# Kernel tuning notes

Hardware: AMD Instinct MI355X
Metric: run time of the kernel (lower is better)

## Reference

```python
"""One inference step of a hybrid decoder trunk (DEPTH layers) run for two request groups that share the same weights.

Each layer is post-norm with DeepNorm residual scaling. Two token mixers run in parallel on the same layer input x: A is an xLSTM mLSTM matrix memory and B is an HGRN2 gated linear recurrence with state expansion. Both read from ONE combined input projection whose columns are partitioned among all head groups and the two merge gates. Each branch is projected to D_MODEL, the branches are merged with per-channel sigmoid gates, and one output projection follows:
    x1 = LayerNorm(alpha * x + W_out(sig(g_a) * A(x) W_a + sig(g_b) * B(x) W_b))
    y  = LayerNorm(alpha * x1 + relu(x1 W_up)^2 W_down)

Inputs
  x_prompt       (BATCH, SEQ, D_MODEL)            new sequences, positions 0..SEQ-1
  x_sample       (DEC_BATCH, DEC_SEQ, D_MODEL)    new tokens at positions PAST_LEN..PAST_LEN+DEC_SEQ-1
  state_mlstm_C  (DEPTH, DEC_BATCH, ML_HEADS, ML_DK, ML_DV)  stabilised mLSTM matrix memory (true C = exp(m) * C)
  state_mlstm_n  (DEPTH, DEC_BATCH, ML_HEADS, ML_DK)         stabilised mLSTM normaliser
  state_mlstm_m  (DEPTH, DEC_BATCH, ML_HEADS)                mLSTM running-max stabiliser
  state_hgrn_S   (DEPTH, DEC_BATCH, HG_HEADS, HG_DK, HG_DV)  HGRN2 expanded state
  followed by the weights.

Output tuple
  (y_prompt (BATCH, SEQ, D_MODEL), y_sample (DEC_BATCH, DEC_SEQ, D_MODEL),
   new_C_prompt (DEPTH, BATCH, ML_HEADS, ML_DK, ML_DV), new_n_prompt (DEPTH, BATCH, ML_HEADS, ML_DK),
   new_m_prompt (DEPTH, BATCH, ML_HEADS), new_S_prompt (DEPTH, BATCH, HG_HEADS, HG_DK, HG_DV),
   new_C_sample (DEPTH, DEC_BATCH, ML_HEADS, ML_DK, ML_DV), new_n_sample (DEPTH, DEC_BATCH, ML_HEADS, ML_DK),
   new_m_sample (DEPTH, DEC_BATCH, ML_HEADS), new_S_sample (DEPTH, DEC_BATCH, HG_HEADS, HG_DK, HG_DV))
"""
import math
import jax, jax.numpy as jnp
from jax import lax

D_MODEL = 2048
BATCH = 4
SEQ = 2048
DEPTH = 1
DEC_BATCH = 128
DEC_SEQ = 8

ML_HEADS = 4
ML_DK = 256
ML_DV = 512
ML_QK = ML_HEADS * ML_DK
ML_V = ML_HEADS * ML_DV
HG_HEADS = 8
HG_DK = 128
HG_DV = 256
HG_K = HG_HEADS * HG_DK
HG_V = HG_HEADS * HG_DV
D_FF = 4 * D_MODEL
CHUNK = 64
LN_EPS = 1e-5
DEEPNORM_ALPHA = (2.0 * DEPTH) ** 0.25
DEEPNORM_BETA = (8.0 * DEPTH) ** -0.25
SPLITS = (ML_QK, ML_QK, ML_V, ML_HEADS, ML_HEADS, ML_V, HG_K, HG_K, HG_V, HG_V, D_MODEL, D_MODEL)
D_IN = sum(SPLITS)


def _layernorm(x, g, b):
    xf = x.astype(jnp.float32)
    mu = jnp.mean(xf, axis=-1, keepdims=True)
    var = jnp.mean(jnp.square(xf - mu), axis=-1, keepdims=True)
    return ((xf - mu) * lax.rsqrt(var + LN_EPS) * g.astype(jnp.float32) + b.astype(jnp.float32)).astype(x.dtype)


def _split_chunks(a, nc, L):
    a = a.reshape(a.shape[:2] + (nc, L) + a.shape[3:])
    return jnp.moveaxis(a, 2, 0)


def _merge_chunks(h):
    h = jnp.moveaxis(h, 0, 2)
    return h.reshape(h.shape[:2] + (h.shape[2] * h.shape[3],) + h.shape[4:])


def _mlstm(q, k, v, ig, lf, C0, n0, m0):
    """Stabilised mLSTM, exact per-token recurrence evaluated chunkwise.
    q, k (B,H,T,DK); v (B,H,T,DV); ig (log input gate), lf (log forget gate) (B,H,T);
    C0 (B,H,DK,DV), n0 (B,H,DK), m0 (B,H). All float32."""
    T = q.shape[2]
    L = math.gcd(T, CHUNK)
    nc = T // L
    causal = jnp.tril(jnp.ones((L, L), dtype=bool))

    def step(carry, xs):
        C, n, m = carry
        qc, kc, vc, igc, lfc = xs
        b = jnp.cumsum(lfc, axis=-1)
        logd = b[..., :, None] - b[..., None, :] + igc[..., None, :]
        logd = jnp.where(causal, logd, -jnp.inf)
        inter = b + m[..., None]
        m_t = jnp.maximum(inter, jnp.max(logd, axis=-1))
        d = jnp.exp(logd - m_t[..., None])
        w_inter = jnp.exp(inter - m_t)
        s = jnp.einsum('bhtk,bhsk->bhts', qc, kc) * d
        num = jnp.einsum('bhts,bhsv->bhtv', s, vc) + w_inter[..., None] * jnp.einsum('bhtk,bhkv->bhtv', qc, C)
        den = jnp.sum(s, axis=-1) + w_inter * jnp.einsum('bhtk,bhk->bht', qc, n)
        h = num / jnp.maximum(jnp.abs(den), jnp.exp(-m_t))[..., None]
        m_new = m_t[..., -1]
        w_end = jnp.exp(b[..., -1:] - b + igc - m_new[..., None])
        decay = jnp.exp(b[..., -1] + m - m_new)
        C_new = decay[..., None, None] * C + jnp.einsum('bhs,bhsk,bhsv->bhkv', w_end, kc, vc)
        n_new = decay[..., None] * n + jnp.einsum('bhs,bhsk->bhk', w_end, kc)
        return (C_new, n_new, m_new), h

    xs = (_split_chunks(q, nc, L), _split_chunks(k, nc, L), _split_chunks(v, nc, L),
          _split_chunks(ig, nc, L), _split_chunks(lf, nc, L))
    (C, n, m), h = lax.scan(step, (C0, n0, m0), xs)
    return _merge_chunks(h), C, n, m


def _hgrn2(q, lf, kin, i, S0):
    """HGRN2 recurrence S_t = diag(f_t) S_{t-1} + (1 - f_t) i_t^T, o_t = S_t^T q_t, chunkwise.
    q, lf (= log f), kin (= 1 - f) (B,H,T,DK); i (B,H,T,DV); S0 (B,H,DK,DV). All float32."""
    T = q.shape[2]
    L = math.gcd(T, CHUNK)
    nc = T // L
    causal = jnp.tril(jnp.ones((L, L), dtype=bool))

    def step(S, xs):
        qc, lfc, kc, ic = xs
        G = jnp.cumsum(lfc, axis=2)
        rel = G[:, :, :, None, :] - G[:, :, None, :, :]
        rel = jnp.where(causal[:, :, None], rel, -jnp.inf)
        a = jnp.sum(qc[:, :, :, None, :] * jnp.exp(rel) * kc[:, :, None, :, :], axis=-1)
        o = jnp.einsum('bhts,bhsv->bhtv', a, ic) + jnp.einsum('bhtk,bhkv->bhtv', qc * jnp.exp(G), S)
        G_end = G[:, :, -1]
        S_new = jnp.exp(G_end)[..., None] * S + jnp.einsum('bhsk,bhsv->bhkv', kc * jnp.exp(G_end[:, :, None] - G), ic)
        return S_new, o

    xs = (_split_chunks(q, nc, L), _split_chunks(lf, nc, L), _split_chunks(kin, nc, L), _split_chunks(i, nc, L))
    S, o = lax.scan(step, S0, xs)
    return _merge_chunks(o), S


def _heads(a, n_heads):
    B, T, _ = a.shape
    return a.reshape(B, T, n_heads, -1).transpose(0, 2, 1, 3).astype(jnp.float32)


def _unheads(h):
    B, H, T, D = h.shape
    return h.transpose(0, 2, 1, 3).reshape(B, T, H * D)


def _layer(x, C0, n0, m0, S0, lb, w_in, b_ig, b_fg, ml_norm_g, hg_norm_g,
           w_branch_a, w_branch_b, w_out, ln1_g, ln1_b, w_up, w_down, ln2_g, ln2_b):
    f32 = jnp.float32
    offs = []
    acc = 0
    for s in SPLITS[:-1]:
        acc += s
        offs.append(acc)
    proj = jnp.einsum('btd,de->bte', x, w_in)
    (ml_q, ml_k, ml_v, ml_i, ml_f, ml_o, hg_q, hg_f, hg_i, hg_g, gate_a, gate_b) = jnp.split(proj, offs, axis=-1)

    q = _heads(ml_q, ML_HEADS)
    k = _heads(ml_k, ML_HEADS) * (ML_DK ** -0.5)
    v = _heads(ml_v, ML_HEADS)
    ig = (ml_i.astype(f32) + b_ig.astype(f32)).transpose(0, 2, 1)
    lf = jax.nn.log_sigmoid(ml_f.astype(f32) + b_fg.astype(f32)).transpose(0, 2, 1)
    h, C, n, m = _mlstm(q, k, v, ig, lf, C0.astype(f32), n0.astype(f32), m0.astype(f32))
    mu = jnp.mean(h, axis=-1, keepdims=True)
    var = jnp.mean(jnp.square(h - mu), axis=-1, keepdims=True)
    h = _unheads((h - mu) * lax.rsqrt(var + LN_EPS)) * ml_norm_g.astype(f32)
    branch_a = (h * jax.nn.sigmoid(ml_o.astype(f32))).astype(x.dtype)

    hq = _heads(hg_q, HG_HEADS)
    lbh = lb.reshape(HG_HEADS, 1, HG_DK)
    f = lbh + (1.0 - lbh) * jax.nn.sigmoid(_heads(hg_f, HG_HEADS))
    o, S = _hgrn2(hq, jnp.log(f), 1.0 - f, _heads(hg_i, HG_HEADS), S0.astype(f32))
    o = o * lax.rsqrt(jnp.mean(jnp.square(o), axis=-1, keepdims=True) + LN_EPS)
    o = _unheads(o) * hg_norm_g.astype(f32)
    branch_b = (o * jax.nn.silu(hg_g.astype(f32))).astype(x.dtype)

    ya = jnp.einsum('btv,vd->btd', branch_a, w_branch_a)
    yb = jnp.einsum('btv,vd->btd', branch_b, w_branch_b)
    merged = jax.nn.sigmoid(gate_a) * ya + jax.nn.sigmoid(gate_b) * yb
    mix = jnp.einsum('btd,de->bte', merged, w_out)
    x1 = _layernorm(DEEPNORM_ALPHA * x + mix, ln1_g, ln1_b)

    hid = jnp.square(jax.nn.relu(jnp.einsum('btd,df->btf', x1, w_up)))
    ff = jnp.einsum('btf,fd->btd', hid, w_down)
    y = _layernorm(DEEPNORM_ALPHA * x1 + ff, ln2_g, ln2_b)
    dt = x.dtype
    return y, C.astype(dt), n.astype(dt), m.astype(dt), S.astype(dt)


def setup_inputs(seed: int = 0) -> dict:
    key = jax.random.key(seed)
    ks = jax.random.split(key, 24)
    f32 = jnp.float32

    def nrm(k, shape, s):
        return jax.random.normal(k, shape, f32) * s

    return {
        "x_prompt": nrm(ks[0], (BATCH, SEQ, D_MODEL), 1.0),
        "x_sample": nrm(ks[1], (DEC_BATCH, DEC_SEQ, D_MODEL), 1.0),
        "state_mlstm_C": nrm(ks[2], (DEPTH, DEC_BATCH, ML_HEADS, ML_DK, ML_DV), 1.0),
        "state_mlstm_n": nrm(ks[3], (DEPTH, DEC_BATCH, ML_HEADS, ML_DK), 1.0),
        "state_mlstm_m": jax.random.uniform(ks[4], (DEPTH, DEC_BATCH, ML_HEADS), f32, 0.0, 3.0),
        "state_hgrn_S": nrm(ks[5], (DEPTH, DEC_BATCH, HG_HEADS, HG_DK, HG_DV), 1.0),
        "hg_lb_logits": nrm(ks[6], (DEPTH + 1, HG_K), 0.1),
        "w_in": nrm(ks[7], (DEPTH, D_MODEL, D_IN), D_MODEL ** -0.5),
        "b_ig": nrm(ks[8], (DEPTH, ML_HEADS), 0.1),
        "b_fg": jnp.linspace(3.0, 6.0, ML_HEADS, dtype=f32)[None, :] + nrm(ks[9], (DEPTH, ML_HEADS), 0.1),
        "ml_norm_g": 1.0 + nrm(ks[10], (DEPTH, ML_V), 0.05),
        "hg_norm_g": 1.0 + nrm(ks[11], (DEPTH, HG_V), 0.05),
        "w_branch_a": nrm(ks[12], (DEPTH, ML_V, D_MODEL), ML_V ** -0.5),
        "w_branch_b": nrm(ks[13], (DEPTH, HG_V, D_MODEL), HG_V ** -0.5),
        "w_out": nrm(ks[14], (DEPTH, D_MODEL, D_MODEL), DEEPNORM_BETA * D_MODEL ** -0.5),
        "ln1_g": 1.0 + nrm(ks[15], (DEPTH, D_MODEL), 0.05),
        "ln1_b": nrm(ks[16], (DEPTH, D_MODEL), 0.02),
        "w_up": nrm(ks[17], (DEPTH, D_MODEL, D_FF), D_MODEL ** -0.5),
        "w_down": nrm(ks[18], (DEPTH, D_FF, D_MODEL), DEEPNORM_BETA * D_FF ** -0.5),
        "ln2_g": 1.0 + nrm(ks[19], (DEPTH, D_MODEL), 0.05),
        "ln2_b": nrm(ks[20], (DEPTH, D_MODEL), 0.02),
    }


def reference(x_prompt, x_sample, state_mlstm_C, state_mlstm_n, state_mlstm_m, state_hgrn_S,
              hg_lb_logits, w_in, b_ig, b_fg, ml_norm_g, hg_norm_g, w_branch_a, w_branch_b, w_out,
              ln1_g, ln1_b, w_up, w_down, ln2_g, ln2_b):
    dt = x_prompt.dtype
    lb_all = jnp.cumsum(jax.nn.softmax(hg_lb_logits.astype(jnp.float32), axis=0), axis=0)
    xp, xs = x_prompt, x_sample
    Cp_l, np_l, mp_l, Sp_l = [], [], [], []
    Cs_l, ns_l, ms_l, Ss_l = [], [], [], []
    for l in range(DEPTH):
        params = (lb_all[l], w_in[l], b_ig[l], b_fg[l], ml_norm_g[l], hg_norm_g[l],
                  w_branch_a[l], w_branch_b[l], w_out[l], ln1_g[l], ln1_b[l], w_up[l], w_down[l], ln2_g[l], ln2_b[l])
        C0 = jnp.zeros((BATCH, ML_HEADS, ML_DK, ML_DV), dt)
        n0 = jnp.zeros((BATCH, ML_HEADS, ML_DK), dt)
        m0 = jnp.zeros((BATCH, ML_HEADS), dt)
        S0 = jnp.zeros((BATCH, HG_HEADS, HG_DK, HG_DV), dt)
        xp, Cp, n_p, mp, Sp = _layer(xp, C0, n0, m0, S0, *params)
        xs, Cs, n_s, ms, Ss = _layer(xs, state_mlstm_C[l], state_mlstm_n[l], state_mlstm_m[l], state_hgrn_S[l], *params)
        Cp_l.append(Cp); np_l.append(n_p); mp_l.append(mp); Sp_l.append(Sp)
        Cs_l.append(Cs); ns_l.append(n_s); ms_l.append(ms); Ss_l.append(Ss)
    return (xp, xs,
            jnp.stack(Cp_l), jnp.stack(np_l), jnp.stack(mp_l), jnp.stack(Sp_l),
            jnp.stack(Cs_l), jnp.stack(ns_l), jnp.stack(ms_l), jnp.stack(Ss_l))
```

## Files before the change

### kernel.hip

```cpp
#include <hip/hip_runtime.h>
#include <hip/hip_cooperative_groups.h>
#include <cstdio>
#include <cstdint>
namespace cg = cooperative_groups;

#define LAS __attribute__((address_space(3)))
typedef unsigned short bf16_t;
typedef short bf16x8 __attribute__((ext_vector_type(8)));
typedef short bf16x4 __attribute__((ext_vector_type(4)));
typedef float f32x4 __attribute__((ext_vector_type(4)));
typedef float f32x2 __attribute__((ext_vector_type(2)));
typedef unsigned u32x4 __attribute__((ext_vector_type(4)));
typedef unsigned u32x2 __attribute__((ext_vector_type(2)));

constexpr int D = 2048, NTP = 8192, NTS = 1024, NT = 9216, DIN = 16392, NP = 16384, DFF = 8192;
constexpr int C_MLQ = 0, C_MLK = 1024, C_MLV = 2048, C_MLO = 4096, C_HGQ = 6144, C_HGF = 7168, C_HGI = 8192, C_HGG = 10240, C_GA = 12288, C_GB = 14336;
constexpr float LN_EPS = 1e-5f;
constexpr float ALPHA = 1.189207115002721f;
constexpr size_t O_Y = 0, O_CP = 18874368, O_NP = 20971520, O_MP = 20975616, O_SP = 20975632, O_CS = 22024208, O_NS = 89133072, O_MS = 89264144, O_SS = 89264656;
constexpr size_t WS_CTL = 0;
constexpr size_t WS_WIN = 4096;
constexpr size_t WS_WA = WS_WIN + (size_t)NP * D * 2;
constexpr size_t WS_WB = WS_WA + (size_t)D * D * 2;
constexpr size_t WS_WOUT = WS_WB + (size_t)D * D * 2;
constexpr size_t WS_WUP = WS_WOUT + (size_t)D * D * 2;
constexpr size_t WS_WDN = WS_WUP + (size_t)DFF * D * 2;
constexpr size_t WS_XB = WS_WDN + (size_t)DFF * D * 2;
constexpr size_t WS_GATES = WS_XB + (size_t)NT * D * 2;
constexpr size_t WS_DEN = WS_GATES + (size_t)NT * 8 * 4;
constexpr size_t WS_MT = WS_DEN + (size_t)NT * 4 * 4;
constexpr size_t WS_PROJ = WS_MT + (size_t)NT * 4 * 4;
constexpr size_t WS_HA = WS_PROJ + (size_t)NT * NP * 2;
constexpr size_t WS_OB = WS_HA + (size_t)NT * D * 4;
constexpr size_t WS_BRA = WS_OB + (size_t)NT * D * 4;
constexpr size_t WS_BRB = WS_BRA + (size_t)NT * D * 2;
constexpr size_t WS_MRG = WS_BRB + (size_t)NT * D * 2;
constexpr size_t WS_END = WS_MRG + (size_t)NT * D * 2;
constexpr size_t WS_TMP = WS_HA;
constexpr size_t WS_Z1 = WS_OB;
constexpr size_t WS_X1F = WS_PROJ;
constexpr size_t WS_X1B = WS_X1F + (size_t)NT * D * 4;
constexpr size_t WS_HID = WS_X1B + (size_t)NT * D * 2;
constexpr size_t WS_Z2 = WS_HA;
static_assert(WS_HID + (size_t)NT * DFF * 2 <= WS_HA, "overlay overflow");

constexpr int LDS_BYTES = 163840;

struct Params {
    const float *xp, *xs, *C0, *n0, *m0, *S0, *lbl, *w_in, *b_ig, *b_fg, *mlg, *hgg, *w_a, *w_b, *w_out, *ln1g, *ln1b, *w_up, *w_dn, *ln2g, *ln2b;
    float* out; unsigned char* ws;
    int ph_lo, ph_hi;
};

__device__ __forceinline__ unsigned pk2(float lo, float hi) { unsigned r; asm("v_cvt_pk_bf16_f32 %0, %1, %2" : "=v"(r) : "v"(lo), "v"(hi)); return r; }
__device__ __forceinline__ float bflo(unsigned u) { return __uint_as_float(u << 16); }
__device__ __forceinline__ float bfhi(unsigned u) { return __uint_as_float(u & 0xffff0000u); }
__device__ __forceinline__ float bf1(unsigned short b) { return __uint_as_float(((unsigned)b) << 16); }
__device__ __forceinline__ float sigmoidf_(float x) { return __builtin_amdgcn_rcpf(1.f + __expf(-x)); }
__device__ __forceinline__ float wave_sum(float v) {
#pragma unroll
    for (int o = 1; o < 64; o <<= 1) v += __shfl_xor(v, o);
    return v;
}
#define LDS_WAIT() asm volatile("s_waitcnt lgkmcnt(0)" ::: "memory")

namespace pg8 {
#define PG8_LAS __attribute__((address_space(3)))
constexpr int BM = 256, BK = 64, HALF = 128, HTB = HALF * BK * 2, STAGE_BYTES = 8 * HTB, NXCD = 8, WGM = 8;
__host__ __device__ __forceinline__ int lds_byte(int r, int c) { const int st = (r >> 4) * 2 + (c >> 5), rr = r & 15, cc = c & 31, ob = rr * 64 + cc * 2; return st * 1024 + (ob ^ (((ob >> 9) & 1) << 5)); }
__host__ __device__ __forceinline__ void stage_rc(int b, int& R, int& C) { const int st = b / 1024, sb = b % 1024, swz = sb ^ (((sb >> 9) & 1) << 5); R = (st >> 1) * 16 + swz / 64; C = (st & 1) * 32 + (swz % 64) / 2; }
__host__ __device__ __forceinline__ int perm32(int rho) { const int n = rho >> 4, i = rho & 15; return 8 * (i >> 2) + 4 * n + (i & 3); }
struct Unit { int pm, pn; };
struct Gemm { const bf16_t* A; const bf16_t* Bt; int M, N, K; };
struct StaticOrder {
    int nM, nN, nwg, G, c;
    __host__ __device__ void init(int M, int N, int G_, int c_) { nM = M / BM; nN = N / BM; nwg = nM * nN; G = G_; c = c_; }
    __host__ __device__ bool next(int i, Unit& u) const {
        const long L = (long)i * G + c; if (L >= nwg) return false;
        int wgid = (int)L; { const int q = nwg / NXCD, r = nwg % NXCD, xcd = wgid % NXCD, off = wgid / NXCD; wgid = (xcd < r ? xcd * (q + 1) : r * (q + 1) + (xcd - r) * q) + off; }
        const int nig = WGM * nN, gid = wgid / nig, fm = gid * WGM, gsz = (nM - fm) < WGM ? (nM - fm) : WGM;
        u.pm = fm + ((wgid % nig) % gsz); u.pn = (wgid % nig) / gsz; return true;
    }
    __device__ __forceinline__ void a_ready(const Unit&) const {}
    __device__ __forceinline__ void done(const Unit&) const {}
};
struct EpiProj {
    static constexpr bool PERM = true, AFTER_DRAIN = false;
    bf16_t* O; int ldc;
    __device__ __forceinline__ void operator()(const f32x4 (&acc)[2][2][4][2], const Unit& u, int wr, int wc, int fr, int fq) const {
        const int row0 = u.pm * BM + wr * 64 + fr, col0 = u.pn * BM + wc * 32 + 8 * fq;
#pragma unroll
        for (int ai = 0; ai < 2; ++ai)
#pragma unroll
            for (int m = 0; m < 4; ++m) { bf16_t* rowp = O + (size_t)(row0 + ai * HALF + m * 16) * ldc + col0;
#pragma unroll
                for (int bj = 0; bj < 2; ++bj) { const f32x4 v0 = acc[ai][bj][m][0], v1 = acc[ai][bj][m][1];
                    u32x4 o; o.x = pk2(v0[0], v0[1]); o.y = pk2(v0[2], v0[3]); o.z = pk2(v1[0], v1[1]); o.w = pk2(v1[2], v1[3]);
                    *(u32x4*)(rowp + bj * HALF) = o; } }
    }
};
struct EpiHid {
    static constexpr bool PERM = true, AFTER_DRAIN = false;
    bf16_t* O; int ldc;
    __device__ __forceinline__ void operator()(const f32x4 (&acc)[2][2][4][2], const Unit& u, int wr, int wc, int fr, int fq) const {
        const int row0 = u.pm * BM + wr * 64 + fr, col0 = u.pn * BM + wc * 32 + 8 * fq;
#pragma unroll
        for (int ai = 0; ai < 2; ++ai)
#pragma unroll
            for (int m = 0; m < 4; ++m) { bf16_t* rowp = O + (size_t)(row0 + ai * HALF + m * 16) * ldc + col0;
#pragma unroll
                for (int bj = 0; bj < 2; ++bj) { f32x4 v0 = acc[ai][bj][m][0], v1 = acc[ai][bj][m][1];
#pragma unroll
                    for (int e = 0; e < 4; ++e) { const float a = fmaxf(v0[e], 0.f), b = fmaxf(v1[e], 0.f); v0[e] = a * a; v1[e] = b * b; }
                    u32x4 o; o.x = pk2(v0[0], v0[1]); o.y = pk2(v0[2], v0[3]); o.z = pk2(v1[0], v1[1]); o.w = pk2(v1[2], v1[3]);
                    *(u32x4*)(rowp + bj * HALF) = o; } }
    }
};
template <int PASS> struct EpiMerge {
    static constexpr bool PERM = true, AFTER_DRAIN = false;
    const bf16_t* proj; float* tmp; bf16_t* O;
    __device__ __forceinline__ void operator()(const f32x4 (&acc)[2][2][4][2], const Unit& u, int wr, int wc, int fr, int fq) const {
        const int row0 = u.pm * BM + wr * 64 + fr, col0 = u.pn * BM + wc * 32 + 8 * fq;
#pragma unroll
        for (int ai = 0; ai < 2; ++ai)
#pragma unroll
            for (int m = 0; m < 4; ++m) { const size_t row = (size_t)(row0 + ai * HALF + m * 16);
#pragma unroll
                for (int bj = 0; bj < 2; ++bj) { const int col = col0 + bj * HALF;
                    const u32x4 gv = *(const u32x4*)(proj + row * NP + (PASS == 0 ? C_GA : C_GB) + col);
                    f32x4 s0, s1;
                    s0[0] = sigmoidf_(bflo(gv.x)); s0[1] = sigmoidf_(bfhi(gv.x)); s0[2] = sigmoidf_(bflo(gv.y)); s0[3] = sigmoidf_(bfhi(gv.y));
                    s1[0] = sigmoidf_(bflo(gv.z)); s1[1] = sigmoidf_(bfhi(gv.z)); s1[2] = sigmoidf_(bflo(gv.w)); s1[3] = sigmoidf_(bfhi(gv.w));
                    f32x4 v0 = acc[ai][bj][m][0] * s0, v1 = acc[ai][bj][m][1] * s1;
                    float* tp = tmp + row * D + col;
                    if (PASS == 0) { *(f32x4*)tp = v0; *(f32x4*)(tp + 4) = v1; }
                    else { v0 += *(const f32x4*)tp; v1 += *(const f32x4*)(tp + 4);
                        u32x4 o; o.x = pk2(v0[0], v0[1]); o.y = pk2(v0[2], v0[3]); o.z = pk2(v1[0], v1[1]); o.w = pk2(v1[2], v1[3]);
                        *(u32x4*)(O + row * D + col) = o; }
                    __builtin_amdgcn_sched_barrier(0); } }
    }
};
struct EpiRes {
    static constexpr bool PERM = false, AFTER_DRAIN = false;
    const float* rA; const float* rB; int split; float* Z;
    __device__ __forceinline__ void operator()(const f32x4 (&acc)[2][2][4][2], const Unit& u, int wr, int wc, int fr, int fq) const {
        const int row0 = u.pm * BM + wr * 64 + fr, col0 = u.pn * BM + wc * 32 + 4 * fq;
#pragma unroll
        for (int ai = 0; ai < 2; ++ai)
#pragma unroll
            for (int m = 0; m < 4; ++m) { const int row = row0 + ai * HALF + m * 16;
                const float* rp = (row < split ? rA + (size_t)row * D : rB + (size_t)(row - split) * D) + col0;
                float* zp = Z + (size_t)row * D + col0;
#pragma unroll
                for (int bj = 0; bj < 2; ++bj)
#pragma unroll
                    for (int n = 0; n < 2; ++n) { const f32x4 r = *(const f32x4*)(rp + bj * HALF + n * 16);
                        *(f32x4*)(zp + bj * HALF + n * 16) = r * ALPHA + acc[ai][bj][m][n]; } }
    }
};

template <class Epi, class Sched>
__device__ __forceinline__ void gemm_phase(PG8_LAS unsigned char* lds, const Gemm g, const Sched& S, const Epi& E) {
    const int tid = threadIdx.x, wid = __builtin_amdgcn_readfirstlane(tid >> 6), lane = tid & 63, wr = wid >> 2, wc = wid & 3, fr = lane & 15, fq = lane >> 4;
    const int K = g.K, nt = K / BK;
    unsigned voffA[2], voffB[2];
#pragma unroll
    for (int i = 0; i < 2; ++i) { int R, C; stage_rc(tid * 16 + i * 8192, R, C); const int Rb = Epi::PERM ? ((R & ~31) + perm32(R & 31)) : R;
        voffA[i] = (unsigned)(R * K + C) * 2u; voffB[i] = (unsigned)(Rb * K + C) * 2u; }
    const size_t kstep = (size_t)(BK * 2);
    const size_t hstep = (size_t)HALF * K * 2;
    const size_t tstep = 2 * hstep;
    const unsigned ldsw = (unsigned)wid * 1024u;
    const int aoff = lds_byte(wr * 64 + fr, fq * 8), boff = lds_byte(wc * 32 + fr, fq * 8);
#define PG8_SA(b, h) (((b) * 2 + (h)) * HTB)
#define PG8_SB(b, h) ((4 + (b) * 2 + (h)) * HTB)
#define PG8_STAGE(bufoff, gbase, voff) do { _Pragma("unroll") for (int _i = 0; _i < 2; ++_i) \
        __builtin_amdgcn_global_load_lds((const unsigned*)((const char*)(gbase) + (voff)[_i]), (PG8_LAS unsigned*)(lds + (bufoff) + ldsw + _i * 8192), 16, 0, 0); } while (0)
#define PG8_LDA(dst, b, h) do { _Pragma("unroll") for (int m = 0; m < 4; ++m) _Pragma("unroll") for (int k = 0; k < 2; ++k) dst[m][k] = *(const PG8_LAS bf16x8*)(lds + PG8_SA(b, h) + aoff + m * 2048 + k * 1024); } while (0)
#define PG8_LDB(dst, b, h) do { _Pragma("unroll") for (int n = 0; n < 2; ++n) _Pragma("unroll") for (int k = 0; k < 2; ++k) dst[n][k] = *(const PG8_LAS bf16x8*)(lds + PG8_SB(b, h) + boff + n * 2048 + k * 1024); } while (0)
#define PG8_MMA(ai, bj, At, Bt) do { __builtin_amdgcn_s_setprio(1); _Pragma("unroll") for (int m = 0; m < 4; ++m) _Pragma("unroll") for (int n = 0; n < 2; ++n) _Pragma("unroll") for (int k = 0; k < 2; ++k) \
        acc[ai][bj][m][n] = __builtin_amdgcn_mfma_f32_16x16x32_bf16(Bt[n][k], At[m][k], acc[ai][bj][m][n], 0, 0, 0); __builtin_amdgcn_s_setprio(0); } while (0)
#define PG8_WAIT_V(n) asm volatile("s_waitcnt vmcnt(" #n ")" ::: "memory")
#define PG8_WAIT_L(n) asm volatile("s_waitcnt lgkmcnt(" #n ")" ::: "memory")
#define PG8_BAR __builtin_amdgcn_s_barrier()
#define PG8_SCHED __builtin_amdgcn_sched_barrier(0)
    Unit cur, nxt; int ui = 0;
    if (!S.next(0, cur)) return;
    f32x4 acc[2][2][4][2];
#pragma unroll
    for (int a = 0; a < 2; ++a)
#pragma unroll
        for (int b = 0; b < 2; ++b)
#pragma unroll
            for (int m = 0; m < 4; ++m)
#pragma unroll
                for (int n = 0; n < 2; ++n) acc[a][b][m][n] = (f32x4){0.f, 0.f, 0.f, 0.f};
    bf16x8 At[4][2], B0[2][2], B1[2][2];
    const char* cA = (const char*)g.A + (size_t)cur.pm * tstep; const char* cB = (const char*)g.Bt + (size_t)cur.pn * tstep;
    S.a_ready(cur);
    PG8_STAGE(PG8_SB(0, 0), cB, voffB); PG8_STAGE(PG8_SA(0, 0), cA, voffA); PG8_STAGE(PG8_SB(0, 1), cB + hstep, voffB); PG8_STAGE(PG8_SA(0, 1), cA + hstep, voffA);
    if (wr == 1) PG8_BAR;
    PG8_WAIT_V(4); PG8_BAR;
    PG8_STAGE(PG8_SB(1, 0), cB + kstep, voffB); PG8_STAGE(PG8_SA(1, 0), cA + kstep, voffA); PG8_STAGE(PG8_SB(1, 1), cB + hstep + kstep, voffB);
    PG8_WAIT_V(6); PG8_BAR;
    for (;;) {
        const bool has_next = S.next(ui + 1, nxt);
        const char* nA = has_next ? (const char*)g.A + (size_t)nxt.pm * tstep : cA; const char* nB = has_next ? (const char*)g.Bt + (size_t)nxt.pn * tstep : cB;
        for (int t = 0; t < nt; t += 2) {
            const bool last = (t == nt - 2);
            const char* a1 = cA + (size_t)(t + 1) * kstep;
            const char* a2 = last ? nA : cA + (size_t)(t + 2) * kstep; const char* b2 = last ? nB : cB + (size_t)(t + 2) * kstep;
            const char* a3 = a2 + kstep; const char* b3 = b2 + kstep;
            if (last && has_next) S.a_ready(nxt);
            PG8_LDB(B0, 0, 0); PG8_SCHED; PG8_LDA(At, 0, 0); PG8_STAGE(PG8_SA(1, 1), a1 + hstep, voffA);
            PG8_WAIT_L(8); PG8_BAR; PG8_WAIT_L(0); PG8_MMA(0, 0, At, B0); PG8_BAR; PG8_SCHED;
            PG8_LDB(B1, 0, 1); PG8_STAGE(PG8_SB(0, 0), b2, voffB);
            PG8_BAR; PG8_WAIT_L(0); PG8_MMA(0, 1, At, B1); PG8_BAR;
            PG8_LDA(At, 0, 1); PG8_STAGE(PG8_SA(0, 0), a2, voffA);
            PG8_BAR; PG8_WAIT_L(0); PG8_MMA(1, 0, At, B0); PG8_BAR; PG8_SCHED;
            PG8_STAGE(PG8_SB(0, 1), b2 + hstep, voffB);
            PG8_WAIT_V(6); PG8_BAR; PG8_MMA(1, 1, At, B1); PG8_BAR;
            PG8_LDB(B0, 1, 0); PG8_SCHED; PG8_LDA(At, 1, 0); PG8_STAGE(PG8_SA(0, 1), a2 + hstep, voffA);
            PG8_WAIT_L(8); PG8_BAR; PG8_WAIT_L(0); PG8_MMA(0, 0, At, B0); PG8_BAR; PG8_SCHED;
            PG8_LDB(B1, 1, 1); PG8_STAGE(PG8_SB(1, 0), b3, voffB);
            PG8_BAR; PG8_WAIT_L(0); PG8_MMA(0, 1, At, B1); PG8_BAR;
            PG8_LDA(At, 1, 1); PG8_STAGE(PG8_SA(1, 0), a3, voffA);
            PG8_BAR; PG8_WAIT_L(0); PG8_MMA(1, 0, At, B0); PG8_BAR; PG8_SCHED;
            PG8_STAGE(PG8_SB(1, 1), b3 + hstep, voffB);
            PG8_WAIT_V(6); PG8_BAR; PG8_MMA(1, 1, At, B1); PG8_BAR;
        }
        if constexpr (!Epi::AFTER_DRAIN) { E(acc, cur, wr, wc, fr, fq); S.done(cur); }
        if (!has_next) break;
#pragma unroll
        for (int a = 0; a < 2; ++a)
#pragma unroll
            for (int b = 0; b < 2; ++b)
#pragma unroll
                for (int m = 0; m < 4; ++m)
#pragma unroll
                    for (int n = 0; n < 2; ++n) acc[a][b][m][n] = (f32x4){0.f, 0.f, 0.f, 0.f};
        cur = nxt; cA = nA; cB = nB; ++ui;
    }
    PG8_WAIT_V(0);
    if (wr == 0) PG8_BAR;
    PG8_BAR;
    if constexpr (Epi::AFTER_DRAIN) { E.fused(acc, cur, wr, wc, fr, fq, lds, wid, lane); S.done(cur); }
#undef PG8_SA
#undef PG8_SB
#undef PG8_STAGE
#undef PG8_LDA
#undef PG8_LDB
#undef PG8_MMA
#undef PG8_WAIT_V
#undef PG8_WAIT_L
#undef PG8_BAR
#undef PG8_SCHED
}
}

__device__ __forceinline__ void transpose_item(const float* __restrict__ W, int src_ld, int src_col, bf16_t* __restrict__ WT, int K, int dst_row, int k0, LAS float* scr, int lane) {
#pragma unroll 8
    for (int i = 0; i < 32; ++i) { const int kk = 2 * i + (lane >> 5); scr[kk * 33 + (lane & 31)] = W[(size_t)(k0 + kk) * src_ld + src_col + (lane & 31)]; }
    LDS_WAIT();
    const int c = lane & 7;
#pragma unroll
    for (int j = 0; j < 4; ++j) { const int n = (lane >> 3) + 8 * j; const LAS float* s = scr + (8 * c) * 33 + n;
        u32x4 o; o.x = pk2(s[0 * 33], s[1 * 33]); o.y = pk2(s[2 * 33], s[3 * 33]); o.z = pk2(s[4 * 33], s[5 * 33]); o.w = pk2(s[6 * 33], s[7 * 33]);
        *(u32x4*)(WT + (size_t)(dst_row + n) * K + k0 + 8 * c) = o; }
    LDS_WAIT();
}
__device__ __forceinline__ float log_sigmoid_(float x) { return fminf(x, 0.f) - log1pf(expf(-fabsf(x))); }

__device__ __forceinline__ void phase_prep(const Params& p, LAS unsigned char* lds) {
    const int tid = threadIdx.x, lane = tid & 63, wave = tid >> 6;
    LAS float* wg = (LAS float*)lds;
    LAS float* scr = (LAS float*)(lds + 65536 + wave * 8704);
    for (int d = tid; d < D; d += 512) {
        const f32x4 a = *(const f32x4*)(p.w_in + (size_t)d * DIN + 4096), b = *(const f32x4*)(p.w_in + (size_t)d * DIN + 4100);
        *(LAS f32x4*)(wg + d * 8) = a; *(LAS f32x4*)(wg + d * 8 + 4) = b;
    }
    bf16_t* WIN = (bf16_t*)(p.ws + WS_WIN); bf16_t* WA = (bf16_t*)(p.ws + WS_WA); bf16_t* WB = (bf16_t*)(p.ws + WS_WB);
    bf16_t* WOUT = (bf16_t*)(p.ws + WS_WOUT); bf16_t* WUP = (bf16_t*)(p.ws + WS_WUP); bf16_t* WDN = (bf16_t*)(p.ws + WS_WDN);
    const int gw = blockIdx.x * 8 + wave, NGW = gridDim.x * 8;
    constexpr int I_IN = 32 * 512, I_SQ = 32 * 64, I_UP = 32 * 256, I_DN = 128 * 64, NITEMS = I_IN + 3 * I_SQ + I_UP + I_DN;
    for (int it = gw; it < NITEMS; it += NGW) {
        int r = it;
        if (r < I_IN) { const int kb = r >> 9, nb = r & 511, n0 = nb * 32; transpose_item(p.w_in, DIN, n0 + (n0 >= 4096 ? 8 : 0), WIN, D, n0, kb * 64, scr, lane); continue; } r -= I_IN;
        if (r < I_SQ) { const int kb = r >> 6, nb = r & 63; transpose_item(p.w_a, D, nb * 32, WA, D, nb * 32, kb * 64, scr, lane); continue; } r -= I_SQ;
        if (r < I_SQ) { const int kb = r >> 6, nb = r & 63; transpose_item(p.w_b, D, nb * 32, WB, D, nb * 32, kb * 64, scr, lane); continue; } r -= I_SQ;
        if (r < I_SQ) { const int kb = r >> 6, nb = r & 63; transpose_item(p.w_out, D, nb * 32, WOUT, D, nb * 32, kb * 64, scr, lane); continue; } r -= I_SQ;
        if (r < I_UP) { const int kb = r >> 8, nb = r & 255; transpose_item(p.w_up, DFF, nb * 32, WUP, D, nb * 32, kb * 64, scr, lane); continue; } r -= I_UP;
        { const int kb = r >> 6, nb = r & 63; transpose_item(p.w_dn, D, nb * 32, WDN, DFF, nb * 32, kb * 64, scr, lane); }
    }
    __syncthreads();
    bf16_t* XB = (bf16_t*)(p.ws + WS_XB); float* GATES = (float*)(p.ws + WS_GATES);
    for (int row = gw; row < NT; row += NGW) {
        const float* xr = row < NTP ? p.xp + (size_t)row * D : p.xs + (size_t)(row - NTP) * D;
        float gs[8];
#pragma unroll
        for (int e = 0; e < 8; ++e) gs[e] = 0.f;
#pragma unroll
        for (int j = 0; j < 8; ++j) {
            const f32x4 v = ((const f32x4*)xr)[lane + 64 * j];
            u32x2 o; o.x = pk2(v[0], v[1]); o.y = pk2(v[2], v[3]);
            ((u32x2*)(XB + (size_t)row * D))[lane + 64 * j] = o;
#pragma unroll
            for (int e = 0; e < 4; ++e) { const int d = 4 * (lane + 64 * j) + e;
                const f32x4 w0 = *(const LAS f32x4*)(wg + d * 8), w1 = *(const LAS f32x4*)(wg + d * 8 + 4);
#pragma unroll
                for (int q = 0; q < 4; ++q) { gs[q] += v[e] * w0[q]; gs[4 + q] += v[e] * w1[q]; } }
        }
#pragma unroll
        for (int e = 0; e < 8; ++e) gs[e] = wave_sum(gs[e]);
        if (lane < 4) { float gi = lane == 0 ? gs[0] : lane == 1 ? gs[1] : lane == 2 ? gs[2] : gs[3];
            float gf = lane == 0 ? gs[4] : lane == 1 ? gs[5] : lane == 2 ? gs[6] : gs[7];
            GATES[(size_t)row * 8 + lane] = gi + p.b_ig[lane];
            GATES[(size_t)row * 8 + 4 + lane] = log_sigmoid_(gf + p.b_fg[lane]); }
    }
}

template <bool IS_ML>
__device__ __forceinline__ void chain_item(const Params& p, LAS unsigned char* lds, int bh, int sl) {
    constexpr int DK = IS_ML ? 256 : 128, NPC = DK / 64, NRB = DK / 16;
    constexpr int QS = (DK + 8) * 2, TS = 144, VRS = 272;
    constexpr int OFF_Q = 0, OFF_K = OFF_Q + 64 * QS, OFF_KT = OFF_K + 64 * QS, OFF_VT = OFF_KT + DK * TS, OFF_VR = OFF_VT + 128 * TS, OFF_P = OFF_VR + 64 * VRS, OFF_SM = OFF_P + 64 * TS;
    static_assert(OFF_SM + 10240 + 16 <= LDS_BYTES, "chain LDS");
    const int tid = threadIdx.x, lane = tid & 63, w = tid >> 6, g = lane >> 4, c16 = lane & 15;
    const int b = IS_ML ? (bh >> 2) : (bh >> 3), h = IS_ML ? (bh & 3) : (bh & 7);
    const bool isden = IS_ML && sl == 4;
    const int qcol = IS_ML ? C_MLQ + h * 256 : C_HGQ + h * 128, kcol = IS_ML ? C_MLK + h * 256 : C_HGF + h * 128;
    const int vcol = IS_ML ? C_MLV + h * 512 + (isden ? 0 : sl) * 128 : C_HGI + h * 256 + sl * 128;
    const bf16_t* proj = (const bf16_t*)(p.ws + WS_PROJ);
    const float* GATES = (const float*)(p.ws + WS_GATES);
    const size_t tok0 = (size_t)b * 2048;
    LAS unsigned char* Q = lds + OFF_Q; LAS unsigned char* Kr = lds + OFF_K; LAS unsigned char* KT = lds + OFF_KT;
    LAS unsigned char* VT = lds + OFF_VT; LAS unsigned char* VR = lds + OFF_VR; LAS unsigned char* P = lds + OFF_P;
    LAS float* SM = (LAS float*)(lds + OFF_SM);
    LAS float* SMW = SM + w * 320;
    const int prow = tid >> 3, pseg = tid & 7;
    u32x4 pq[NPC], pk[NPC], pv[2]; float pig = 0.f, plf = 0.f;
    auto prefetch = [&](int c) {
        const bf16_t* rp = proj + (tok0 + c * 64 + prow) * NP;
#pragma unroll
        for (int i = 0; i < NPC; ++i) { pq[i] = *(const u32x4*)(rp + qcol + i * 64 + pseg * 8); pk[i] = *(const u32x4*)(rp + kcol + i * 64 + pseg * 8); }
        if (!isden) {
#pragma unroll
            for (int i = 0; i < 2; ++i) pv[i] = *(const u32x4*)(rp + vcol + i * 64 + pseg * 8); }
        if (IS_ML) { pig = GATES[(tok0 + c * 64 + lane) * 8 + h]; plf = GATES[(tok0 + c * 64 + lane) * 8 + 4 + h]; }
    };
    prefetch(0);
    f32x4 S[NRB];
#pragma unroll
    for (int i = 0; i < NRB; ++i) S[i] = (f32x4){0.f, 0.f, 0.f, 0.f};
    float m_prev = 0.f;
    float lbk = 0.f;
    if (!IS_ML) { const int k = tid & 127; lbk = sigmoidf_(p.lbl[h * 128 + k] - p.lbl[1024 + h * 128 + k]); }
    float* OUT = (float*)(p.ws + (IS_ML ? WS_HA : WS_OB));
    const int ocol = IS_ML ? h * 512 + sl * 128 + w * 16 + c16 : h * 256 + sl * 128 + w * 16 + c16;

    for (int c = 0; c < 32; ++c) {
#pragma unroll
        for (int i = 0; i < NPC; ++i) { *(LAS u32x4*)(Q + prow * QS + (i * 64 + pseg * 8) * 2) = pq[i]; *(LAS u32x4*)(Kr + prow * QS + (i * 64 + pseg * 8) * 2) = pk[i]; }
        if (!isden) {
#pragma unroll
            for (int i = 0; i < 2; ++i) *(LAS u32x4*)(VR + prow * VRS + (i * 64 + pseg * 8) * 2) = pv[i]; }
        const float ig = pig, lf = plf;
        if (c + 1 < 32) prefetch(c + 1);
        __syncthreads();
        float a_t = 0.f, M_t = 0.f, wint = 1.f, mt = 0.f, decay = 1.f, m_new = 0.f;
        if (IS_ML) {
            float bt = lf;
#pragma unroll
            for (int o = 1; o < 64; o <<= 1) { const float y = __shfl_up(bt, o); if (lane >= o) bt += y; }
            a_t = ig - bt;
            float cm = a_t;
#pragma unroll
            for (int o = 1; o < 64; o <<= 1) { const float y = __shfl_up(cm, o); if (lane >= o) cm = fmaxf(cm, y); }
            M_t = fmaxf(m_prev, cm);
            const float M_end = __shfl(M_t, 63), b_end = __shfl(bt, 63);
            wint = __expf(m_prev - M_t); mt = bt + M_t;
            const float wend = __expf(a_t - M_end);
            decay = __expf(m_prev - M_end); m_new = b_end + M_end;
            SMW[lane] = a_t; SMW[64 + lane] = M_t; SMW[128 + lane] = wint; SMW[192 + lane] = mt; SMW[256 + lane] = wend;
            LDS_WAIT();
            { const int sp = tid & 31, seg = tid >> 5;
                const f32x2 wv = *(const LAS f32x2*)(SMW + 256 + 2 * sp); const float w0 = wv[0] * 0.0625f, w1 = wv[1] * 0.0625f;
                const u32x4 r0a = *(const LAS u32x4*)(Kr + (2 * sp) * QS + seg * 32), r0b = *(const LAS u32x4*)(Kr + (2 * sp) * QS + seg * 32 + 16);
                const u32x4 r1a = *(const LAS u32x4*)(Kr + (2 * sp + 1) * QS + seg * 32), r1b = *(const LAS u32x4*)(Kr + (2 * sp + 1) * QS + seg * 32 + 16);
                const unsigned x0[8] = {r0a.x, r0a.y, r0a.z, r0a.w, r0b.x, r0b.y, r0b.z, r0b.w};
                const unsigned x1[8] = {r1a.x, r1a.y, r1a.z, r1a.w, r1b.x, r1b.y, r1b.z, r1b.w};
#pragma unroll
                for (int e = 0; e < 8; ++e) {
                    *(LAS unsigned*)(KT + (seg * 16 + 2 * e) * TS + sp * 4) = pk2(bflo(x0[e]) * w0, bflo(x1[e]) * w1);
                    *(LAS unsigned*)(KT + (seg * 16 + 2 * e + 1) * TS + sp * 4) = pk2(bfhi(x0[e]) * w0, bfhi(x1[e]) * w1); }
            }
        } else {
            const int k = tid & 127, tq = tid >> 7;
            float G[16], kc[16], qv[16];
            float run = 0.f;
#pragma unroll
            for (int i = 0; i < 16; ++i) { const int t = tq * 16 + i;
                const float x = bf1(*(const LAS unsigned short*)(Kr + t * QS + k * 2));
                qv[i] = bf1(*(const LAS unsigned short*)(Q + t * QS + k * 2));
                const float sp_ = __builtin_amdgcn_rcpf(1.f + __expf(-x)), sm_ = __builtin_amdgcn_rcpf(1.f + __expf(x));
                const float f = lbk + (1.f - lbk) * sp_;
                kc[i] = (1.f - lbk) * sm_;
                run += __logf(f); G[i] = run; }
            SM[tq * 128 + k] = run;
            __syncthreads();
            const float t0 = SM[k], t1 = SM[128 + k], t2 = SM[256 + k], t3 = SM[384 + k];
            const float pre = (tq > 0 ? t0 : 0.f) + (tq > 1 ? t1 : 0.f) + (tq > 2 ? t2 : 0.f);
            const float Gend = (t0 + t1) + (t2 + t3);
            if (tq == 0) SM[512 + k] = __expf(Gend);
            unsigned kt[8];
#pragma unroll
            for (int i = 0; i < 16; i += 2) {
                const float d0 = Gend - (pre + G[i]), d1 = Gend - (pre + G[i + 1]);
                const float kg0 = kc[i] * __expf(d0), kg1 = kc[i + 1] * __expf(d1);
                const float qg0 = qv[i] * __expf(-d0), qg1 = qv[i + 1] * __expf(-d1);
                const unsigned kp = pk2(kg0, kg1), qp = pk2(qg0, qg1);
                kt[i >> 1] = kp;
                *(LAS unsigned short*)(Kr + (tq * 16 + i) * QS + k * 2) = (unsigned short)(kp & 0xffffu);
                *(LAS unsigned short*)(Kr + (tq * 16 + i + 1) * QS + k * 2) = (unsigned short)(kp >> 16);
                *(LAS unsigned short*)(Q + (tq * 16 + i) * QS + k * 2) = (unsigned short)(qp & 0xffffu);
                *(LAS unsigned short*)(Q + (tq * 16 + i + 1) * QS + k * 2) = (unsigned short)(qp >> 16); }
            *(LAS u32x4*)(KT + k * TS + tq * 32) = (u32x4){kt[0], kt[1], kt[2], kt[3]};
            *(LAS u32x4*)(KT + k * TS + tq * 32 + 16) = (u32x4){kt[4], kt[5], kt[6], kt[7]};
        }
        if (!isden && tid < 256) { const int sp = tid & 31, seg = tid >> 5;
            const u32x4 r0a = *(const LAS u32x4*)(VR + (2 * sp) * VRS + seg * 32), r0b = *(const LAS u32x4*)(VR + (2 * sp) * VRS + seg * 32 + 16);
            const u32x4 r1a = *(const LAS u32x4*)(VR + (2 * sp + 1) * VRS + seg * 32), r1b = *(const LAS u32x4*)(VR + (2 * sp + 1) * VRS + seg * 32 + 16);
            const unsigned x0[8] = {r0a.x, r0a.y, r0a.z, r0a.w, r0b.x, r0b.y, r0b.z, r0b.w};
            const unsigned x1[8] = {r1a.x, r1a.y, r1a.z, r1a.w, r1b.x, r1b.y, r1b.z, r1b.w};
#pragma unroll
            for (int e = 0; e < 8; ++e) {
                *(LAS unsigned*)(VT + (seg * 16 + 2 * e) * TS + sp * 4) = (x0[e] & 0xffffu) | (x1[e] << 16);
                *(LAS unsigned*)(VT + (seg * 16 + 2 * e + 1) * TS + sp * 4) = (x0[e] >> 16) | (x1[e] & 0xffff0000u); }
        }
        if (!IS_ML) __syncthreads();
        { const int tr = w >> 1;
#pragma unroll
            for (int ti = 0; ti < 2; ++ti) { const int tc = (w & 1) * 2 + ti;
                f32x4 acc = (f32x4){0.f, 0.f, 0.f, 0.f};
                if (tc <= tr) {
#pragma unroll
                    for (int kk = 0; kk < DK / 32; ++kk) {
                        const bf16x8 A = *(const LAS bf16x8*)(Q + (tr * 16 + c16) * QS + (kk * 32 + g * 8) * 2);
                        const bf16x8 B = *(const LAS bf16x8*)(Kr + (tc * 16 + c16) * QS + (kk * 32 + g * 8) * 2);
                        acc = __builtin_amdgcn_mfma_f32_16x16x32_bf16(A, B, acc, 0, 0, 0); }
                }
                const int s = tc * 16 + c16;
                float as_ = 0.f; f32x4 Mv = (f32x4){0.f, 0.f, 0.f, 0.f};
                if (IS_ML) { as_ = SMW[s]; Mv = *(const LAS f32x4*)(SMW + 64 + tr * 16 + g * 4); }
#pragma unroll
                for (int j = 0; j < 4; ++j) { const int t = tr * 16 + g * 4 + j;
                    float v = acc[j];
                    if (IS_ML) { v = v * 0.0625f * __expf(fminf(as_ - Mv[j], 0.f)); }
                    v = (s <= t) ? v : 0.f;
                    *(LAS unsigned short*)(P + t * TS + s * 2) = (unsigned short)(pk2(v, 0.f) & 0xffffu); }
            }
        }
        __syncthreads();
        if (!isden || w == 0) {
            bf16x8 Bv[2];
            if (isden) { const short one = (c16 == 0) ? (short)0x3F80 : (short)0;
                Bv[0] = (bf16x8){one, one, one, one, one, one, one, one}; Bv[1] = Bv[0]; }
            else {
#pragma unroll
                for (int ks = 0; ks < 2; ++ks) Bv[ks] = *(const LAS bf16x8*)(VT + (w * 16 + c16) * TS + (ks * 32 + g * 8) * 2); }
            if (!IS_ML) {
#pragma unroll
                for (int rb = 0; rb < NRB; ++rb) { const f32x4 dv = *(const LAS f32x4*)(SM + 512 + rb * 16 + g * 4); S[rb] = S[rb] * dv; } }
            f32x4 o2[4];
#pragma unroll
            for (int tt = 0; tt < 4; ++tt) o2[tt] = (f32x4){0.f, 0.f, 0.f, 0.f};
#pragma unroll
            for (int i = 0; i < NRB / 2; ++i) {
                const unsigned b0 = pk2(S[2 * i][0], S[2 * i][1]), b1 = pk2(S[2 * i][2], S[2 * i][3]), b2 = pk2(S[2 * i + 1][0], S[2 * i + 1][1]), b3 = pk2(S[2 * i + 1][2], S[2 * i + 1][3]);
                const u32x4 bu = (u32x4){b0, b1, b2, b3};
                const bf16x8 Bs = __builtin_bit_cast(bf16x8, bu);
#pragma unroll
                for (int tt = 0; tt < 4; ++tt) {
                    const u32x2 a0 = *(const LAS u32x2*)(Q + (tt * 16 + c16) * QS + ((2 * i) * 16 + g * 4) * 2);
                    const u32x2 a1 = *(const LAS u32x2*)(Q + (tt * 16 + c16) * QS + ((2 * i + 1) * 16 + g * 4) * 2);
                    const u32x4 au = (u32x4){a0.x, a0.y, a1.x, a1.y};
                    o2[tt] = __builtin_amdgcn_mfma_f32_16x16x32_bf16(__builtin_bit_cast(bf16x8, au), Bs, o2[tt], 0, 0, 0); }
                if ((i & 1) == 1) __builtin_amdgcn_sched_barrier(0);
            }
            if (IS_ML) {
#pragma unroll
                for (int tt = 0; tt < 4; ++tt) o2[tt] = o2[tt] * *(const LAS f32x4*)(SMW + 128 + tt * 16 + g * 4); }
#pragma unroll
            for (int tt = 0; tt < 4; ++tt) {
#pragma unroll
                for (int ks = 0; ks < 2; ++ks) { const bf16x8 A = *(const LAS bf16x8*)(P + (tt * 16 + c16) * TS + (ks * 32 + g * 8) * 2);
                    o2[tt] = __builtin_amdgcn_mfma_f32_16x16x32_bf16(A, Bv[ks], o2[tt], 0, 0, 0); } }
#pragma unroll
            for (int tt = 0; tt < 4; ++tt)
#pragma unroll
                for (int j = 0; j < 4; ++j) { const int t = tt * 16 + g * 4 + j;
                    const float v = o2[tt][j];
                    const size_t tok = tok0 + c * 64 + t;
                    if (isden) { const float mtt = SMW[192 + t];
                        if (c16 == 0) { ((float*)(p.ws + WS_DEN))[tok * 4 + h] = v; ((float*)(p.ws + WS_MT))[tok * 4 + h] = mtt; } }
                    else OUT[tok * D + ocol] = v; }
            __builtin_amdgcn_sched_barrier(0);
#pragma unroll
            for (int rb = 0; rb < NRB; ++rb) {
                f32x4 acc = IS_ML ? S[rb] * decay : S[rb];
#pragma unroll
                for (int ks = 0; ks < 2; ++ks) { const bf16x8 A = *(const LAS bf16x8*)(KT + (rb * 16 + c16) * TS + (ks * 32 + g * 8) * 2);
                    acc = __builtin_amdgcn_mfma_f32_16x16x32_bf16(A, Bv[ks], acc, 0, 0, 0); }
                S[rb] = acc;
                if ((rb & 3) == 3) __builtin_amdgcn_sched_barrier(0); }
        }
        m_prev = m_new;
        __syncthreads();
    }
    if (IS_ML) {
        if (!isden) { float* Co = p.out + O_CP + (size_t)bh * 256 * 512 + sl * 128 + w * 16 + c16;
#pragma unroll
            for (int rb = 0; rb < NRB; ++rb)
#pragma unroll
                for (int j = 0; j < 4; ++j) Co[(size_t)(rb * 16 + g * 4 + j) * 512] = S[rb][j]; }
        else if (w == 0) {
            if (c16 == 0) {
#pragma unroll
                for (int rb = 0; rb < NRB; ++rb)
#pragma unroll
                    for (int j = 0; j < 4; ++j) p.out[O_NP + (size_t)bh * 256 + rb * 16 + g * 4 + j] = S[rb][j]; }
            if (lane == 0) p.out[O_MP + bh] = m_prev; }
    } else {
        float* So = p.out + O_SP + (size_t)bh * 128 * 256 + sl * 128 + w * 16 + c16;
#pragma unroll
        for (int rb = 0; rb < NRB; ++rb)
#pragma unroll
            for (int j = 0; j < 4; ++j) So[(size_t)(rb * 16 + g * 4 + j) * 256] = S[rb][j];
    }
}

template <bool IS_ML>
__device__ __forceinline__ void stream_item(const Params& p, LAS unsigned char* lds, int bh) {
    constexpr int K = IS_ML ? 256 : 128, V = IS_ML ? 512 : 256, NH = IS_ML ? 4 : 8;
    constexpr int CG = V / 4, RG = 512 / CG, NR = K / RG, U = 8;
    constexpr int OFF_A = 0, OFF_B = OFF_A + K * 64, OFF_DEC = OFF_B + K * 64, OFF_VV = OFF_DEC + K * 4, OFF_PP = OFF_VV + 8 * V * 4, OFF_PART = OFF_PP + 256, OFF_QN = OFF_PART + 2048, OFF_RED = OFF_QN + 256;
    static_assert(OFF_RED + RG * 8 * V * 4 <= LDS_BYTES, "stream LDS");
    LAS float* A16 = (LAS float*)(lds + OFF_A); LAS float* B16 = (LAS float*)(lds + OFF_B); LAS float* DEC = (LAS float*)(lds + OFF_DEC);
    LAS float* VV = (LAS float*)(lds + OFF_VV); LAS float* PP = (LAS float*)(lds + OFF_PP); LAS float* PART = (LAS float*)(lds + OFF_PART);
    LAS float* QN = (LAS float*)(lds + OFF_QN); LAS float* RED = (LAS float*)(lds + OFF_RED);
    const int tid = threadIdx.x, lane = tid & 63, w = tid >> 6;
    const int b = bh / NH, h = bh % NH;
    const size_t tok0 = (size_t)NTP + (size_t)b * 8;
    const bf16_t* proj = (const bf16_t*)(p.ws + WS_PROJ);
    float wint[8], a_[8], M_[8], mt[8]; float decay = 1.f, m_new = 0.f;
#pragma unroll
    for (int t = 0; t < 8; ++t) { wint[t] = 1.f; a_[t] = 0.f; M_[t] = 0.f; mt[t] = 0.f; }
    if (IS_ML) {
        const float* GATES = (const float*)(p.ws + WS_GATES);
        const float m0 = p.m0[bh];
        float bt = 0.f, cm = -3.0e38f, wend[8];
#pragma unroll
        for (int t = 0; t < 8; ++t) { const float ig = GATES[(tok0 + t) * 8 + h], lf = GATES[(tok0 + t) * 8 + 4 + h];
            bt += lf; a_[t] = ig - bt; cm = fmaxf(cm, a_[t]); M_[t] = fmaxf(m0, cm); mt[t] = bt + M_[t]; wint[t] = __expf(m0 - M_[t]); }
        const float M_end = M_[7];
        decay = __expf(m0 - M_end); m_new = bt + M_end;
#pragma unroll
        for (int t = 0; t < 8; ++t) wend[t] = __expf(a_[t] - M_end);
        { const int t = tid >> 6, k4 = (tid & 63) * 4;
            const u32x2 qv = *(const u32x2*)(proj + (tok0 + t) * NP + C_MLQ + h * 256 + k4), kv = *(const u32x2*)(proj + (tok0 + t) * NP + C_MLK + h * 256 + k4);
            const float qf[4] = {bflo(qv.x), bfhi(qv.x), bflo(qv.y), bfhi(qv.y)};
            const float kf[4] = {bflo(kv.x) * 0.0625f, bfhi(kv.x) * 0.0625f, bflo(kv.y) * 0.0625f, bfhi(kv.y) * 0.0625f};
            float we = wend[0];
#pragma unroll
            for (int u = 1; u < 8; ++u) we = (t == u) ? wend[u] : we;
#pragma unroll
            for (int e = 0; e < 4; ++e) { A16[(k4 + e) * 16 + t] = qf[e]; A16[(k4 + e) * 16 + 8 + t] = kf[e] * we; B16[(k4 + e) * 16 + t] = qf[e]; B16[(k4 + e) * 16 + 8 + t] = kf[e]; } }
        { const int t = tid >> 6, c8 = (tid & 63) * 8;
            const u32x4 vv = *(const u32x4*)(proj + (tok0 + t) * NP + C_MLV + h * 512 + c8);
            *(LAS f32x4*)(VV + t * V + c8) = (f32x4){bflo(vv.x), bfhi(vv.x), bflo(vv.y), bfhi(vv.y)};
            *(LAS f32x4*)(VV + t * V + c8 + 4) = (f32x4){bflo(vv.z), bfhi(vv.z), bflo(vv.w), bfhi(vv.w)}; }
    } else {
        if (tid < 128) { const int k = tid;
            const float lbk = sigmoidf_(p.lbl[h * 128 + k] - p.lbl[1024 + h * 128 + k]);
            float G[8], kc[8], qv[8]; float run = 0.f;
#pragma unroll
            for (int t = 0; t < 8; ++t) { const float x = bf1(proj[(tok0 + t) * NP + C_HGF + h * 128 + k]); qv[t] = bf1(proj[(tok0 + t) * NP + C_HGQ + h * 128 + k]);
                const float sp_ = __builtin_amdgcn_rcpf(1.f + __expf(-x)), sm_ = __builtin_amdgcn_rcpf(1.f + __expf(x));
                const float f = lbk + (1.f - lbk) * sp_; kc[t] = (1.f - lbk) * sm_; run += __logf(f); G[t] = run; }
            const float dec = __expf(run);
            DEC[k] = dec;
#pragma unroll
            for (int t = 0; t < 8; ++t) { const float e = __expf(run - G[t]), kw = kc[t] * e, qg = qv[t] * __expf(G[t] - run);
                A16[k * 16 + t] = qg * dec; A16[k * 16 + 8 + t] = kw; B16[k * 16 + t] = qg; B16[k * 16 + 8 + t] = kw; } }
        { const int t = tid >> 6, c4 = (tid & 63) * 4;
            const u32x2 vv = *(const u32x2*)(proj + (tok0 + t) * NP + C_HGI + h * 256 + c4);
            *(LAS f32x4*)(VV + t * V + c4) = (f32x4){bflo(vv.x), bfhi(vv.x), bflo(vv.y), bfhi(vv.y)}; }
    }
    __syncthreads();
    { const int pair = tid & 63, t = pair >> 3, s = pair & 7, part = tid >> 6; float acc = 0.f;
#pragma unroll 8
        for (int k = part * (K / 8); k < (part + 1) * (K / 8); ++k) acc += B16[k * 16 + t] * B16[k * 16 + 8 + s];
        PART[part * 64 + pair] = acc; }
    if (IS_ML && tid < 256) { const int dk = tid; const float n0v = p.n0[(size_t)bh * 256 + dk];
        float nn = decay * n0v;
#pragma unroll
        for (int s = 0; s < 8; ++s) nn += A16[dk * 16 + 8 + s];
        p.out[O_NS + (size_t)bh * 256 + dk] = nn;
#pragma unroll
        for (int t = 0; t < 8; ++t) { const float pr = wave_sum(A16[dk * 16 + t] * n0v); if (lane == 0) QN[w * 8 + t] = pr; } }
    __syncthreads();
    if (tid < 64) { const int t = tid >> 3, s = tid & 7; float v = 0.f;
#pragma unroll
        for (int q = 0; q < 8; ++q) v += PART[q * 64 + tid];
        if (IS_ML) { float as_ = a_[0], Mt = M_[0];
#pragma unroll
            for (int u = 1; u < 8; ++u) { as_ = (s == u) ? a_[u] : as_; Mt = (t == u) ? M_[u] : Mt; }
            v *= __expf(fminf(as_ - Mt, 0.f)); }
        PP[tid] = (s <= t) ? v : 0.f; }
    __syncthreads();
    if (IS_ML && tid < 8) { const int t = tid; float den = 0.f;
#pragma unroll
        for (int s = 0; s < 8; ++s) den += PP[t * 8 + s];
        float wi = wint[0], mtt = mt[0];
#pragma unroll
        for (int u = 1; u < 8; ++u) { wi = (t == u) ? wint[u] : wi; mtt = (t == u) ? mt[u] : mtt; }
        den += wi * ((QN[t] + QN[8 + t]) + (QN[16 + t] + QN[24 + t]));
        ((float*)(p.ws + WS_DEN))[(tok0 + t) * 4 + h] = den; ((float*)(p.ws + WS_MT))[(tok0 + t) * 4 + h] = mtt;
        if (t == 0) p.out[O_MS + bh] = m_new; }
    { const int cgid = tid % CG, rg = tid / CG, col = cgid * 4;
        const float* __restrict__ src = (IS_ML ? p.C0 : p.S0) + (size_t)bh * K * V + col;
        float* __restrict__ dst = p.out + (IS_ML ? O_CS : O_SS) + (size_t)bh * K * V + col;
        f32x4 acc[8], vv[8];
#pragma unroll
        for (int t = 0; t < 8; ++t) { acc[t] = (f32x4){0.f, 0.f, 0.f, 0.f}; vv[t] = *(const LAS f32x4*)(VV + t * V + col); }
        for (int r0 = 0; r0 < NR; r0 += U) {
            f32x4 cv[U];
#pragma unroll
            for (int u = 0; u < U; ++u) cv[u] = __builtin_nontemporal_load((const f32x4*)(src + (size_t)(rg + RG * (r0 + u)) * V));
#pragma unroll
            for (int u = 0; u < U; ++u) { const int k = rg + RG * (r0 + u);
                const f32x4 q0 = *(const LAS f32x4*)(A16 + k * 16), q1 = *(const LAS f32x4*)(A16 + k * 16 + 4), k0 = *(const LAS f32x4*)(A16 + k * 16 + 8), k1 = *(const LAS f32x4*)(A16 + k * 16 + 12);
                const float dec = IS_ML ? decay : DEC[k];
                f32x4 cn = cv[u] * dec;
#pragma unroll
                for (int t = 0; t < 4; ++t) { acc[t] += cv[u] * q0[t]; acc[4 + t] += cv[u] * q1[t]; cn += vv[t] * k0[t]; cn += vv[4 + t] * k1[t]; }
                __builtin_nontemporal_store(cn, (f32x4*)(dst + (size_t)k * V));
                __builtin_amdgcn_sched_barrier(0); }
        }
#pragma unroll
        for (int t = 0; t < 8; ++t) *(LAS f32x4*)(RED + (rg * 8 + t) * V + col) = acc[t];
    }
    __syncthreads();
    { float* OUT = (float*)(p.ws + (IS_ML ? WS_HA : WS_OB));
        for (int idx = tid; idx < 8 * CG; idx += 512) { const int t = idx / CG, col = (idx % CG) * 4;
            f32x4 sacc = (f32x4){0.f, 0.f, 0.f, 0.f};
#pragma unroll
            for (int r = 0; r < RG; ++r) sacc += *(const LAS f32x4*)(RED + (r * 8 + t) * V + col);
            if (IS_ML) { float wi = wint[0];
#pragma unroll
                for (int u = 1; u < 8; ++u) wi = (t == u) ? wint[u] : wi;
                sacc *= wi; }
#pragma unroll
            for (int s = 0; s < 8; ++s) sacc += *(const LAS f32x4*)(VV + s * V + col) * PP[t * 8 + s];
            *(f32x4*)(OUT + (tok0 + t) * D + h * V + col) = sacc; } }
    __syncthreads();
}

constexpr int N_ML_CHAIN = 80, N_HG_CHAIN = 64, N_ML_STREAM = 512, N_HG_STREAM = 1024;
constexpr int N_REC_ITEMS = N_ML_CHAIN + N_HG_CHAIN + N_ML_STREAM + N_HG_STREAM;
#ifndef RECMASK
#define RECMASK 15
#endif
__device__ __forceinline__ int queue_next(unsigned* ctr, LAS int* slot) {
    if (threadIdx.x == 0) *slot = (int)atomicAdd(ctr, 1u);
    __syncthreads();
    const int it = *slot;
    __syncthreads();
    return it;
}
__device__ __forceinline__ void phase_rec(const Params& p, LAS unsigned char* lds) {
    unsigned* ctr = (unsigned*)(p.ws + WS_CTL);
    LAS int* slot = (LAS int*)(lds + LDS_BYTES - 16);
    if (RECMASK & 1) for (;;) { const int it = queue_next(ctr + 0, slot); if (it >= N_ML_CHAIN) break; chain_item<true>(p, lds, it / 5, it % 5); }
    if (RECMASK & 2) for (;;) { const int it = queue_next(ctr + 1, slot); if (it >= N_HG_CHAIN) break; chain_item<false>(p, lds, it >> 1, it & 1); }
    if (RECMASK & 4) for (;;) { const int it = queue_next(ctr + 2, slot); if (it >= N_ML_STREAM) break; stream_item<true>(p, lds, it); }
    if (RECMASK & 8) for (;;) { const int it = queue_next(ctr + 3, slot); if (it >= N_HG_STREAM) break; stream_item<false>(p, lds, it); }
}

__device__ __forceinline__ void phase_branch(const Params& p) {
    const int lane = threadIdx.x & 63, gw = blockIdx.x * 8 + (threadIdx.x >> 6), NGW = gridDim.x * 8;
    const bf16_t* proj = (const bf16_t*)(p.ws + WS_PROJ);
    const float* HA = (const float*)(p.ws + WS_HA); const float* OB = (const float*)(p.ws + WS_OB);
    const float* DEN = (const float*)(p.ws + WS_DEN); const float* MT = (const float*)(p.ws + WS_MT);
    bf16_t* BRA = (bf16_t*)(p.ws + WS_BRA); bf16_t* BRB = (bf16_t*)(p.ws + WS_BRB);
    for (int row = gw; row < NT; row += NGW) {
#pragma unroll
        for (int h = 0; h < 4; ++h) {
            const float* hp = HA + (size_t)row * D + h * 512 + lane * 8;
            f32x4 v0 = *(const f32x4*)hp, v1 = *(const f32x4*)(hp + 4);
            const float den = DEN[(size_t)row * 4 + h], mtt = MT[(size_t)row * 4 + h];
            const float inv = 1.f / fmaxf(fabsf(den), expf(-mtt));
            v0 *= inv; v1 *= inv;
            const float mu = wave_sum((v0[0] + v0[1]) + (v0[2] + v0[3]) + (v1[0] + v1[1]) + (v1[2] + v1[3])) * (1.f / 512.f);
            v0 -= mu; v1 -= mu;
            const float var = wave_sum((v0[0] * v0[0] + v0[1] * v0[1]) + (v0[2] * v0[2] + v0[3] * v0[3]) + (v1[0] * v1[0] + v1[1] * v1[1]) + (v1[2] * v1[2] + v1[3] * v1[3])) * (1.f / 512.f);
            const float rstd = 1.f / sqrtf(var + LN_EPS);
            const f32x4 g0 = *(const f32x4*)(p.mlg + h * 512 + lane * 8), g1 = *(const f32x4*)(p.mlg + h * 512 + lane * 8 + 4);
            const u32x4 ov = *(const u32x4*)(proj + (size_t)row * NP + C_MLO + h * 512 + lane * 8);
            const float og[8] = {bflo(ov.x), bfhi(ov.x), bflo(ov.y), bfhi(ov.y), bflo(ov.z), bfhi(ov.z), bflo(ov.w), bfhi(ov.w)};
            float r[8];
#pragma unroll
            for (int e = 0; e < 4; ++e) { r[e] = v0[e] * rstd * g0[e] * sigmoidf_(og[e]); r[4 + e] = v1[e] * rstd * g1[e] * sigmoidf_(og[4 + e]); }
            u32x4 o; o.x = pk2(r[0], r[1]); o.y = pk2(r[2], r[3]); o.z = pk2(r[4], r[5]); o.w = pk2(r[6], r[7]);
            *(u32x4*)(BRA + (size_t)row * D + h * 512 + lane * 8) = o;
        }
#pragma unroll
        for (int h = 0; h < 8; ++h) {
            const f32x4 v = *(const f32x4*)(OB + (size_t)row * D + h * 256 + lane * 4);
            const float ms = wave_sum((v[0] * v[0] + v[1] * v[1]) + (v[2] * v[2] + v[3] * v[3])) * (1.f / 256.f);
            const float rstd = 1.f / sqrtf(ms + LN_EPS);
            const f32x4 g = *(const f32x4*)(p.hgg + h * 256 + lane * 4);
            const u32x2 gv = *(const u32x2*)(proj + (size_t)row * NP + C_HGG + h * 256 + lane * 4);
            const float gg[4] = {bflo(gv.x), bfhi(gv.x), bflo(gv.y), bfhi(gv.y)};
            float r[4];
#pragma unroll
            for (int e = 0; e < 4; ++e) r[e] = v[e] * rstd * g[e] * gg[e] * sigmoidf_(gg[e]);
            u32x2 o; o.x = pk2(r[0], r[1]); o.y = pk2(r[2], r[3]);
            *(u32x2*)(BRB + (size_t)row * D + h * 256 + lane * 4) = o;
        }
    }
}

template <bool WRITE_BF>
__device__ __forceinline__ void phase_ln(const float* Z, const float* gam, const float* bet, float* OF, bf16_t* OBF) {
    const int lane = threadIdx.x & 63, gw = blockIdx.x * 8 + (threadIdx.x >> 6), NGW = gridDim.x * 8;
    for (int row = gw; row < NT; row += NGW) {
        const f32x4* zr = (const f32x4*)(Z + (size_t)row * D);
        f32x4 v[8]; float s = 0.f;
#pragma unroll
        for (int j = 0; j < 8; ++j) { v[j] = zr[lane + 64 * j]; s += (v[j][0] + v[j][1]) + (v[j][2] + v[j][3]); }
        const float mu = wave_sum(s) * (1.f / D); float s2 = 0.f;
#pragma unroll
        for (int j = 0; j < 8; ++j) { v[j] -= mu; s2 += (v[j][0] * v[j][0] + v[j][1] * v[j][1]) + (v[j][2] * v[j][2] + v[j][3] * v[j][3]); }
        const float rstd = 1.f / sqrtf(wave_sum(s2) * (1.f / D) + LN_EPS);
#pragma unroll
        for (int j = 0; j < 8; ++j) { const f32x4 g = ((const f32x4*)gam)[lane + 64 * j], bb = ((const f32x4*)bet)[lane + 64 * j];
            const f32x4 o = v[j] * rstd * g + bb;
            ((f32x4*)(OF + (size_t)row * D))[lane + 64 * j] = o;
            if (WRITE_BF) { u32x2 ob; ob.x = pk2(o[0], o[1]); ob.y = pk2(o[2], o[3]); ((u32x2*)(OBF + (size_t)row * D))[lane + 64 * j] = ob; } }
    }
}

constexpr int N_PHASES = 10;
#ifndef PHMASK
#define PHMASK 1023
#endif
#define PH_BEGIN(k) if ((k) > p.ph_lo && (k) < p.ph_hi) grid.sync(); if ((PHMASK & (1 << (k))) && (k) >= p.ph_lo && (k) < p.ph_hi)
__global__ void __launch_bounds__(512, 2) mega(Params p) {
    extern __shared__ __attribute__((aligned(16))) unsigned char shm[];
    LAS unsigned char* lds = (LAS unsigned char*)shm;
    cg::grid_group grid = cg::this_grid();
    PH_BEGIN(0) phase_prep(p, lds);
    PH_BEGIN(1) { pg8::StaticOrder S; S.init(NT, NP, gridDim.x, blockIdx.x); pg8::Gemm g{(const bf16_t*)(p.ws + WS_XB), (const bf16_t*)(p.ws + WS_WIN), NT, NP, D};
        pg8::EpiProj E{(bf16_t*)(p.ws + WS_PROJ), NP}; pg8::gemm_phase(lds, g, S, E); }
    PH_BEGIN(2) phase_rec(p, lds);
    PH_BEGIN(3) phase_branch(p);
    PH_BEGIN(4) { pg8::StaticOrder S; S.init(NT, D, gridDim.x, blockIdx.x);
        { pg8::Gemm g{(const bf16_t*)(p.ws + WS_BRA), (const bf16_t*)(p.ws + WS_WA), NT, D, D};
            pg8::EpiMerge<0> E{(const bf16_t*)(p.ws + WS_PROJ), (float*)(p.ws + WS_TMP), (bf16_t*)(p.ws + WS_MRG)}; pg8::gemm_phase(lds, g, S, E); }
        __syncthreads();
        { pg8::Gemm g{(const bf16_t*)(p.ws + WS_BRB), (const bf16_t*)(p.ws + WS_WB), NT, D, D};
            pg8::EpiMerge<1> E{(const bf16_t*)(p.ws + WS_PROJ), (float*)(p.ws + WS_TMP), (bf16_t*)(p.ws + WS_MRG)}; pg8::gemm_phase(lds, g, S, E); } }
    PH_BEGIN(5) { pg8::StaticOrder S; S.init(NT, D, gridDim.x, blockIdx.x); pg8::Gemm g{(const bf16_t*)(p.ws + WS_MRG), (const bf16_t*)(p.ws + WS_WOUT), NT, D, D};
        pg8::EpiRes E{p.xp, p.xs, NTP, (float*)(p.ws + WS_Z1)}; pg8::gemm_phase(lds, g, S, E); }
    PH_BEGIN(6) phase_ln<true>((const float*)(p.ws + WS_Z1), p.ln1g, p.ln1b, (float*)(p.ws + WS_X1F), (bf16_t*)(p.ws + WS_X1B));
    PH_BEGIN(7) { pg8::StaticOrder S; S.init(NT, DFF, gridDim.x, blockIdx.x); pg8::Gemm g{(const bf16_t*)(p.ws + WS_X1B), (const bf16_t*)(p.ws + WS_WUP), NT, DFF, D};
        pg8::EpiHid E{(bf16_t*)(p.ws + WS_HID), DFF}; pg8::gemm_phase(lds, g, S, E); }
    PH_BEGIN(8) { pg8::StaticOrder S; S.init(NT, D, gridDim.x, blockIdx.x); pg8::Gemm g{(const bf16_t*)(p.ws + WS_HID), (const bf16_t*)(p.ws + WS_WDN), NT, D, DFF};
        pg8::EpiRes E{(const float*)(p.ws + WS_X1F), (const float*)(p.ws + WS_X1F), NT, (float*)(p.ws + WS_Z2)}; pg8::gemm_phase(lds, g, S, E); }
    PH_BEGIN(9) phase_ln<false>((const float*)(p.ws + WS_Z2), p.ln2g, p.ln2b, p.out + O_Y, nullptr);
}

#ifndef MK_MULTI
#define MK_MULTI 0
#endif
extern "C" void kernel_launch(void* const* d_in, const int* in_sizes, int n_in, void* d_out, int out_size, void* d_ws, size_t ws_size, hipStream_t stream) {
    static int grid = 0;
    if (grid == 0) {
        int dev = 0, cus = 0, per = 0;
        if (n_in != 21 || ws_size < WS_END) { fprintf(stderr, "kernel_launch: unexpected n_in %d / ws_size %zu (need %zu)\n", n_in, ws_size, (size_t)WS_END); grid = -1; return; }
        (void)hipGetDevice(&dev);
        (void)hipDeviceGetAttribute(&cus, hipDeviceAttributeMultiprocessorCount, dev);
        (void)hipFuncSetAttribute((const void*)mega, hipFuncAttributeMaxDynamicSharedMemorySize, LDS_BYTES);
        (void)hipOccupancyMaxActiveBlocksPerMultiprocessor(&per, (const void*)mega, 512, LDS_BYTES);
        if (per < 1) { fprintf(stderr, "kernel_launch: occupancy query says %d blocks per CU\n", per); per = 1; }
        grid = cus;
    }
    if (grid < 0) return;
    (void)hipMemsetAsync((char*)d_ws + WS_CTL, 0, 4096, stream);
    Params p{};
    const float** pp = (const float**)&p;
    for (int i = 0; i < 21; ++i) pp[i] = (const float*)d_in[i];
    p.out = (float*)d_out; p.ws = (unsigned char*)d_ws;
#if MK_MULTI
    for (int ph = 0; ph < N_PHASES; ++ph) { p.ph_lo = ph; p.ph_hi = ph + 1; hipLaunchKernelGGL(mega, dim3(grid), dim3(512), LDS_BYTES, stream, p); }
#else
    p.ph_lo = 0; p.ph_hi = N_PHASES;
    void* args[] = {&p};
    hipError_t e = hipLaunchCooperativeKernel((const void*)mega, dim3(grid), dim3(512), args, LDS_BYTES, stream);
    if (e != hipSuccess) fprintf(stderr, "kernel_launch: cooperative launch failed: %s (grid %d)\n", hipGetErrorString(e), grid);
#endif
}
```

Before: 2.365 ms.

## Replace grid.sync with XCD-hierarchical barrier, split-K tail tiles, wider weight transpose

Replaces cooperative grid.sync between phases with a custom two-level atomic barrier that first gathers blocks per XCD and then across XCDs. The decode-token tail (last 1024 rows) of the N=2048 GEMMs is split-K into 8 slices written as fp32 partials, which are reduced in the merge phase or inside the LayerNorm. This is meant to fill otherwise idle CUs on the tail wave. The weight transpose now moves 64x64 tiles with nontemporal vector loads, and some intra-block syncs become raw s_barrier. The changes add extra partial-buffer traffic and a hand-rolled barrier with spin timeouts, which carries correctness risk.

```diff
diff --git a/kernel.hip b/kernel.hip
--- a/kernel.hip
+++ b/kernel.hip
@@ -19,7 +19,8 @@
 constexpr float ALPHA = 1.189207115002721f;
 constexpr size_t O_Y = 0, O_CP = 18874368, O_NP = 20971520, O_MP = 20975616, O_SP = 20975632, O_CS = 22024208, O_NS = 89133072, O_MS = 89264144, O_SS = 89264656;
 constexpr size_t WS_CTL = 0;
-constexpr size_t WS_WIN = 4096;
+constexpr size_t WS_BAR = 4096;
+constexpr size_t WS_WIN = 32768;
 constexpr size_t WS_WA = WS_WIN + (size_t)NP * D * 2;
 constexpr size_t WS_WB = WS_WA + (size_t)D * D * 2;
 constexpr size_t WS_WOUT = WS_WB + (size_t)D * D * 2;
@@ -35,7 +36,8 @@
 constexpr size_t WS_BRA = WS_OB + (size_t)NT * D * 4;
 constexpr size_t WS_BRB = WS_BRA + (size_t)NT * D * 2;
 constexpr size_t WS_MRG = WS_BRB + (size_t)NT * D * 2;
-constexpr size_t WS_END = WS_MRG + (size_t)NT * D * 2;
+constexpr size_t WS_PART = WS_MRG + (size_t)NT * D * 2;
+constexpr size_t WS_END = WS_PART + (size_t)16 * NTS * D * 4;
 constexpr size_t WS_TMP = WS_HA;
 constexpr size_t WS_Z1 = WS_OB;
 constexpr size_t WS_X1F = WS_PROJ;
@@ -49,7 +51,7 @@
 struct Params {
     const float *xp, *xs, *C0, *n0, *m0, *S0, *lbl, *w_in, *b_ig, *b_fg, *mlg, *hgg, *w_a, *w_b, *w_out, *ln1g, *ln1b, *w_up, *w_dn, *ln2g, *ln2b;
     float* out; unsigned char* ws;
-    int ph_lo, ph_hi;
+    int ph_lo, ph_hi, rep, pad_;
 };
 
 __device__ __forceinline__ unsigned pk2(float lo, float hi) { unsigned r; asm("v_cvt_pk_bf16_f32 %0, %1, %2" : "=v"(r) : "v"(lo), "v"(hi)); return r; }
@@ -63,6 +65,69 @@
     return v;
 }
 #define LDS_WAIT() asm volatile("s_waitcnt lgkmcnt(0)" ::: "memory")
+#define LDS_BAR() do { asm volatile("s_waitcnt lgkmcnt(0)" ::: "memory"); __builtin_amdgcn_s_barrier(); asm volatile("" ::: "memory"); } while (0)
+
+
+#define XB_TMO      128
+#define XB_XCNT(j)  (256  + 64 * (j))
+#define XB_XSUB(j)  (1280 + 64 * (j))
+#define XB_XGEN(j)  (2304 + 64 * (j))
+#define XB_TOP      3328
+#define XB_TOPGEN   3392
+#define XCD_BAR_WORDS 3456
+#define XB_SPIN_CAP (1u << 22)
+__device__ __forceinline__ unsigned xb_ld(unsigned* p)              { return __hip_atomic_load(p, __ATOMIC_RELAXED, __HIP_MEMORY_SCOPE_AGENT); }
+__device__ __forceinline__ unsigned xb_add(unsigned* p, unsigned v) { return __hip_atomic_fetch_add(p, v, __ATOMIC_RELAXED, __HIP_MEMORY_SCOPE_AGENT); }
+__device__ __forceinline__ unsigned xb_xcc_id() { return (unsigned)__builtin_amdgcn_s_getreg((3 << 11) | 20) & 0xFu; }
+#define XB_SPIN(cond, bar) do { unsigned _sp = 0; while (cond) { __builtin_amdgcn_s_sleep(1); \
+    if ((++_sp & 255u) == 0u) { if (xb_ld(&(bar)[XB_TMO])) break; if (_sp > XB_SPIN_CAP) { atomicAdd(&(bar)[XB_TMO], 1u); break; } } } } while (0)
+struct XcdBarrier { unsigned* bar; unsigned x; volatile LAS unsigned* st; };
+__device__ __forceinline__ XcdBarrier xcd_barrier_post(unsigned* bar, volatile LAS unsigned* st) {
+    XcdBarrier b; b.bar = bar; b.x = xb_xcc_id(); b.st = st;
+    if (threadIdx.x == 0) (void)xb_add(&bar[XB_XCNT(b.x)], 1u);
+    return b;
+}
+__device__ __forceinline__ void xcd_barrier_complete(unsigned* bar, unsigned x, unsigned& nloc, unsigned& nx) {
+    const unsigned G = gridDim.x * gridDim.y * gridDim.z;
+    unsigned sum, cnt, mine, sp = 0u;
+    for (;;) {
+        sum = 0u; cnt = 0u; mine = 0u;
+#pragma unroll
+        for (unsigned j = 0; j < 16; ++j) { const unsigned c = xb_ld(&bar[XB_XCNT(j)]); sum += c; cnt += (c > 0u) ? 1u : 0u; mine = (j == x) ? c : mine; }
+        if (sum == G) break;
+        __builtin_amdgcn_s_sleep(1);
+        if ((++sp & 255u) == 0u) { if (xb_ld(&bar[XB_TMO])) break; if (sp > XB_SPIN_CAP) { atomicAdd(&bar[XB_TMO], 1u); break; } }
+    }
+    nloc = mine > 0u ? mine : 1u; nx = cnt > 0u ? cnt : 1u;
+}
+__device__ __forceinline__ void xcd_barrier(const XcdBarrier& b) {
+    asm volatile("s_waitcnt vmcnt(0)" ::: "memory");
+    __syncthreads();
+    if (threadIdx.x == 0) {
+        unsigned* bar = b.bar;
+        __builtin_amdgcn_s_waitcnt(0);
+        unsigned nloc = b.st[0], nx = b.st[1];
+        if (nloc == 0u) { xcd_barrier_complete(bar, b.x, nloc, nx); b.st[0] = nloc; b.st[1] = nx; }
+        const unsigned old = xb_add(&bar[XB_XSUB(b.x)], 1u);
+        const unsigned gen = old / nloc;
+        if (old + 1u == (gen + 1u) * nloc) {
+            __builtin_amdgcn_fence(__ATOMIC_RELEASE, "agent");
+            asm volatile("s_waitcnt vmcnt(0)" ::: "memory");
+            const unsigned og = xb_add(&bar[XB_TOP], 1u);
+            const unsigned tg = og / nx;
+            if (og + 1u == (tg + 1u) * nx) xb_add(&bar[XB_TOPGEN], 1u);
+            else XB_SPIN(xb_ld(&bar[XB_TOPGEN]) == tg, bar);
+            __builtin_amdgcn_fence(__ATOMIC_ACQUIRE, "agent");
+            xb_add(&bar[XB_XGEN(b.x)], 1u);
+            asm volatile("s_waitcnt vmcnt(0)" ::: "memory");
+        } else {
+            XB_SPIN(xb_ld(&bar[XB_XGEN(b.x)]) == gen, bar);
+            __builtin_amdgcn_fence(__ATOMIC_ACQUIRE, "agent");
+            asm volatile("s_waitcnt vmcnt(0)" ::: "memory");
+        }
+    }
+    __syncthreads();
+}
 
 namespace pg8 {
 #define PG8_LAS __attribute__((address_space(3)))
@@ -70,19 +135,33 @@
 __host__ __device__ __forceinline__ int lds_byte(int r, int c) { const int st = (r >> 4) * 2 + (c >> 5), rr = r & 15, cc = c & 31, ob = rr * 64 + cc * 2; return st * 1024 + (ob ^ (((ob >> 9) & 1) << 5)); }
 __host__ __device__ __forceinline__ void stage_rc(int b, int& R, int& C) { const int st = b / 1024, sb = b % 1024, swz = sb ^ (((sb >> 9) & 1) << 5); R = (st >> 1) * 16 + swz / 64; C = (st & 1) * 32 + (swz % 64) / 2; }
 __host__ __device__ __forceinline__ int perm32(int rho) { const int n = rho >> 4, i = rho & 15; return 8 * (i >> 2) + 4 * n + (i & 3); }
-struct Unit { int pm, pn; };
+struct Unit { int pm, pn, k0, nt, mode; };
 struct Gemm { const bf16_t* A; const bf16_t* Bt; int M, N, K; };
 struct StaticOrder {
-    int nM, nN, nwg, G, c;
-    __host__ __device__ void init(int M, int N, int G_, int c_) { nM = M / BM; nN = N / BM; nwg = nM * nN; G = G_; c = c_; }
+    int nM, nN, nwg, G, c, ntk;
+    __host__ __device__ void init(int M, int N, int K, int G_, int c_) { nM = M / BM; nN = N / BM; nwg = nM * nN; G = G_; c = c_; ntk = K / BK; }
+    __host__ __device__ void map(int wgid, Unit& u) const {
+        { const int q = nwg / NXCD, r = nwg % NXCD, xcd = wgid % NXCD, off = wgid / NXCD; wgid = (xcd < r ? xcd * (q + 1) : r * (q + 1) + (xcd - r) * q) + off; }
+        const int nig = WGM * nN, gid = wgid / nig, fm = gid * WGM, gsz = (nM - fm) < WGM ? (nM - fm) : WGM;
+        u.pm = fm + ((wgid % nig) % gsz); u.pn = (wgid % nig) / gsz; u.k0 = 0; u.nt = ntk; u.mode = 0;
+    }
     __host__ __device__ bool next(int i, Unit& u) const {
         const long L = (long)i * G + c; if (L >= nwg) return false;
-        int wgid = (int)L; { const int q = nwg / NXCD, r = nwg % NXCD, xcd = wgid % NXCD, off = wgid / NXCD; wgid = (xcd < r ? xcd * (q + 1) : r * (q + 1) + (xcd - r) * q) + off; }
-        const int nig = WGM * nN, gid = wgid / nig, fm = gid * WGM, gsz = (nM - fm) < WGM ? (nM - fm) : WGM;
-        u.pm = fm + ((wgid % nig) % gsz); u.pn = (wgid % nig) / gsz; return true;
+        map((int)L, u); return true;
     }
     __device__ __forceinline__ void a_ready(const Unit&) const {}
     __device__ __forceinline__ void done(const Unit&) const {}
+};
+struct TailOrder : StaticOrder {
+    int nsub, ksub;
+    __host__ __device__ void init(int K, int G_, int c_) { StaticOrder::init(8192, 2048, K, G_, c_); nsub = 256; ksub = K / 8; }
+    __host__ __device__ bool next(int i, Unit& u) const {
+        const long L = (long)i * G + c;
+        if (L < nwg) { map((int)L, u); return true; }
+        const int j = (int)(L - nwg); if (j >= nsub) return false;
+        const int uu = j >> 3, ks = j & 7;
+        u.pm = 32 + (uu & 3); u.pn = uu >> 2; u.k0 = ks * ksub; u.nt = ksub / BK; u.mode = 1 + ks; return true;
+    }
 };
 struct EpiProj {
     static constexpr bool PERM = true, AFTER_DRAIN = false;
@@ -118,9 +197,10 @@
 };
 template <int PASS> struct EpiMerge {
     static constexpr bool PERM = true, AFTER_DRAIN = false;
-    const bf16_t* proj; float* tmp; bf16_t* O;
+    const bf16_t* proj; float* tmp; bf16_t* O; float* tmpT;
     __device__ __forceinline__ void operator()(const f32x4 (&acc)[2][2][4][2], const Unit& u, int wr, int wc, int fr, int fq) const {
         const int row0 = u.pm * BM + wr * 64 + fr, col0 = u.pn * BM + wc * 32 + 8 * fq;
+        const bool part = u.mode != 0;
 #pragma unroll
         for (int ai = 0; ai < 2; ++ai)
 #pragma unroll
@@ -132,19 +212,21 @@
                     s0[0] = sigmoidf_(bflo(gv.x)); s0[1] = sigmoidf_(bfhi(gv.x)); s0[2] = sigmoidf_(bflo(gv.y)); s0[3] = sigmoidf_(bfhi(gv.y));
                     s1[0] = sigmoidf_(bflo(gv.z)); s1[1] = sigmoidf_(bfhi(gv.z)); s1[2] = sigmoidf_(bflo(gv.w)); s1[3] = sigmoidf_(bfhi(gv.w));
                     f32x4 v0 = acc[ai][bj][m][0] * s0, v1 = acc[ai][bj][m][1] * s1;
-                    float* tp = tmp + row * D + col;
-                    if (PASS == 0) { *(f32x4*)tp = v0; *(f32x4*)(tp + 4) = v1; }
-                    else { v0 += *(const f32x4*)tp; v1 += *(const f32x4*)(tp + 4);
-                        u32x4 o; o.x = pk2(v0[0], v0[1]); o.y = pk2(v0[2], v0[3]); o.z = pk2(v1[0], v1[1]); o.w = pk2(v1[2], v1[3]);
-                        *(u32x4*)(O + row * D + col) = o; }
+                    if (part) { float* tp = tmpT + ((size_t)(u.mode - 1 + 8 * PASS) * NTS + (row - NTP)) * D + col; *(f32x4*)tp = v0; *(f32x4*)(tp + 4) = v1; }
+                    else { float* tp = tmp + row * D + col;
+                        if (PASS == 0) { *(f32x4*)tp = v0; *(f32x4*)(tp + 4) = v1; }
+                        else { v0 += *(const f32x4*)tp; v1 += *(const f32x4*)(tp + 4);
+                            u32x4 o; o.x = pk2(v0[0], v0[1]); o.y = pk2(v0[2], v0[3]); o.z = pk2(v1[0], v1[1]); o.w = pk2(v1[2], v1[3]);
+                            *(u32x4*)(O + row * D + col) = o; } }
                     __builtin_amdgcn_sched_barrier(0); } }
     }
 };
 struct EpiRes {
     static constexpr bool PERM = false, AFTER_DRAIN = false;
-    const float* rA; const float* rB; int split; float* Z;
+    const float* rA; const float* rB; int split; float* Z; float* PT;
     __device__ __forceinline__ void operator()(const f32x4 (&acc)[2][2][4][2], const Unit& u, int wr, int wc, int fr, int fq) const {
         const int row0 = u.pm * BM + wr * 64 + fr, col0 = u.pn * BM + wc * 32 + 4 * fq;
+        const bool part = u.mode != 0;
 #pragma unroll
         for (int ai = 0; ai < 2; ++ai)
 #pragma unroll
@@ -154,15 +236,17 @@
 #pragma unroll
                 for (int bj = 0; bj < 2; ++bj)
 #pragma unroll
-                    for (int n = 0; n < 2; ++n) { const f32x4 r = *(const f32x4*)(rp + bj * HALF + n * 16);
-                        *(f32x4*)(zp + bj * HALF + n * 16) = r * ALPHA + acc[ai][bj][m][n]; } }
+                    for (int n = 0; n < 2; ++n) {
+                        if (part) *(f32x4*)(PT + ((size_t)(u.mode - 1) * NTS + (row - NTP)) * D + col0 + bj * HALF + n * 16) = acc[ai][bj][m][n];
+                        else { const f32x4 r = *(const f32x4*)(rp + bj * HALF + n * 16);
+                            *(f32x4*)(zp + bj * HALF + n * 16) = r * ALPHA + acc[ai][bj][m][n]; } } }
     }
 };
 
 template <class Epi, class Sched>
 __device__ __forceinline__ void gemm_phase(PG8_LAS unsigned char* lds, const Gemm g, const Sched& S, const Epi& E) {
     const int tid = threadIdx.x, wid = __builtin_amdgcn_readfirstlane(tid >> 6), lane = tid & 63, wr = wid >> 2, wc = wid & 3, fr = lane & 15, fq = lane >> 4;
-    const int K = g.K, nt = K / BK;
+    const int K = g.K;
     unsigned voffA[2], voffB[2];
 #pragma unroll
     for (int i = 0; i < 2; ++i) { int R, C; stage_rc(tid * 16 + i * 8192, R, C); const int Rb = Epi::PERM ? ((R & ~31) + perm32(R & 31)) : R;
@@ -196,7 +280,7 @@
 #pragma unroll
                 for (int n = 0; n < 2; ++n) acc[a][b][m][n] = (f32x4){0.f, 0.f, 0.f, 0.f};
     bf16x8 At[4][2], B0[2][2], B1[2][2];
-    const char* cA = (const char*)g.A + (size_t)cur.pm * tstep; const char* cB = (const char*)g.Bt + (size_t)cur.pn * tstep;
+    const char* cA = (const char*)g.A + (size_t)cur.pm * tstep + (size_t)cur.k0 * 2; const char* cB = (const char*)g.Bt + (size_t)cur.pn * tstep + (size_t)cur.k0 * 2;
     S.a_ready(cur);
     PG8_STAGE(PG8_SB(0, 0), cB, voffB); PG8_STAGE(PG8_SA(0, 0), cA, voffA); PG8_STAGE(PG8_SB(0, 1), cB + hstep, voffB); PG8_STAGE(PG8_SA(0, 1), cA + hstep, voffA);
     if (wr == 1) PG8_BAR;
@@ -205,7 +289,8 @@
     PG8_WAIT_V(6); PG8_BAR;
     for (;;) {
         const bool has_next = S.next(ui + 1, nxt);
-        const char* nA = has_next ? (const char*)g.A + (size_t)nxt.pm * tstep : cA; const char* nB = has_next ? (const char*)g.Bt + (size_t)nxt.pn * tstep : cB;
+        const char* nA = has_next ? (const char*)g.A + (size_t)nxt.pm * tstep + (size_t)nxt.k0 * 2 : cA; const char* nB = has_next ? (const char*)g.Bt + (size_t)nxt.pn * tstep + (size_t)nxt.k0 * 2 : cB;
+        const int nt = cur.nt;
         for (int t = 0; t < nt; t += 2) {
             const bool last = (t == nt - 2);
             const char* a1 = cA + (size_t)(t + 1) * kstep;
@@ -259,13 +344,17 @@
 }
 
 __device__ __forceinline__ void transpose_item(const float* __restrict__ W, int src_ld, int src_col, bf16_t* __restrict__ WT, int K, int dst_row, int k0, LAS float* scr, int lane) {
-#pragma unroll 8
-    for (int i = 0; i < 32; ++i) { const int kk = 2 * i + (lane >> 5); scr[kk * 33 + (lane & 31)] = W[(size_t)(k0 + kk) * src_ld + src_col + (lane & 31)]; }
+    const int kr = lane >> 4, n4 = (lane & 15) * 4;
+    f32x4 v[16];
+#pragma unroll
+    for (int i = 0; i < 16; ++i) v[i] = __builtin_nontemporal_load((const f32x4*)(W + (size_t)(k0 + i * 4 + kr) * src_ld + src_col + n4));
+#pragma unroll
+    for (int i = 0; i < 16; ++i) { LAS float* s = scr + (i * 4 + kr) * 65 + n4; s[0] = v[i][0]; s[1] = v[i][1]; s[2] = v[i][2]; s[3] = v[i][3]; }
     LDS_WAIT();
-    const int c = lane & 7;
-#pragma unroll
-    for (int j = 0; j < 4; ++j) { const int n = (lane >> 3) + 8 * j; const LAS float* s = scr + (8 * c) * 33 + n;
-        u32x4 o; o.x = pk2(s[0 * 33], s[1 * 33]); o.y = pk2(s[2 * 33], s[3 * 33]); o.z = pk2(s[4 * 33], s[5 * 33]); o.w = pk2(s[6 * 33], s[7 * 33]);
+    const int c = lane & 7, nn = lane >> 3;
+#pragma unroll
+    for (int j = 0; j < 8; ++j) { const int n = nn + 8 * j; const LAS float* s = scr + (8 * c) * 65 + n;
+        u32x4 o; o.x = pk2(s[0 * 65], s[1 * 65]); o.y = pk2(s[2 * 65], s[3 * 65]); o.z = pk2(s[4 * 65], s[5 * 65]); o.w = pk2(s[6 * 65], s[7 * 65]);
         *(u32x4*)(WT + (size_t)(dst_row + n) * K + k0 + 8 * c) = o; }
     LDS_WAIT();
 }
@@ -274,23 +363,24 @@
 __device__ __forceinline__ void phase_prep(const Params& p, LAS unsigned char* lds) {
     const int tid = threadIdx.x, lane = tid & 63, wave = tid >> 6;
     LAS float* wg = (LAS float*)lds;
-    LAS float* scr = (LAS float*)(lds + 65536 + wave * 8704);
+    LAS float* scr = (LAS float*)(lds + wave * 16640);
+    bf16_t* WIN = (bf16_t*)(p.ws + WS_WIN); bf16_t* WA = (bf16_t*)(p.ws + WS_WA); bf16_t* WB = (bf16_t*)(p.ws + WS_WB);
+    bf16_t* WOUT = (bf16_t*)(p.ws + WS_WOUT); bf16_t* WUP = (bf16_t*)(p.ws + WS_WUP); bf16_t* WDN = (bf16_t*)(p.ws + WS_WDN);
+    const int gw = blockIdx.x * 8 + wave, NGW = gridDim.x * 8;
+    constexpr int I_IN = 32 * 256, I_SQ = 32 * 32, I_UP = 32 * 128, I_DN = 128 * 32, NITEMS = I_IN + 3 * I_SQ + I_UP + I_DN;
+    for (int it = gw; it < NITEMS; it += NGW) {
+        int r = it;
+        if (r < I_IN) { const int kb = r >> 8, nb = r & 255, n0 = nb * 64; transpose_item(p.w_in, DIN, n0 + (n0 >= 4096 ? 8 : 0), WIN, D, n0, kb * 64, scr, lane); continue; } r -= I_IN;
+        if (r < I_SQ) { const int kb = r >> 5, nb = r & 31; transpose_item(p.w_a, D, nb * 64, WA, D, nb * 64, kb * 64, scr, lane); continue; } r -= I_SQ;
+        if (r < I_SQ) { const int kb = r >> 5, nb = r & 31; transpose_item(p.w_b, D, nb * 64, WB, D, nb * 64, kb * 64, scr, lane); continue; } r -= I_SQ;
+        if (r < I_SQ) { const int kb = r >> 5, nb = r & 31; transpose_item(p.w_out, D, nb * 64, WOUT, D, nb * 64, kb * 64, scr, lane); continue; } r -= I_SQ;
+        if (r < I_UP) { const int kb = r >> 7, nb = r & 127; transpose_item(p.w_up, DFF, nb * 64, WUP, D, nb * 64, kb * 64, scr, lane); continue; } r -= I_UP;
+        { const int kb = r >> 5, nb = r & 31; transpose_item(p.w_dn, D, nb * 64, WDN, DFF, nb * 64, kb * 64, scr, lane); }
+    }
+    __syncthreads();
     for (int d = tid; d < D; d += 512) {
         const f32x4 a = *(const f32x4*)(p.w_in + (size_t)d * DIN + 4096), b = *(const f32x4*)(p.w_in + (size_t)d * DIN + 4100);
         *(LAS f32x4*)(wg + d * 8) = a; *(LAS f32x4*)(wg + d * 8 + 4) = b;
-    }
-    bf16_t* WIN = (bf16_t*)(p.ws + WS_WIN); bf16_t* WA = (bf16_t*)(p.ws + WS_WA); bf16_t* WB = (bf16_t*)(p.ws + WS_WB);
-    bf16_t* WOUT = (bf16_t*)(p.ws + WS_WOUT); bf16_t* WUP = (bf16_t*)(p.ws + WS_WUP); bf16_t* WDN = (bf16_t*)(p.ws + WS_WDN);
-    const int gw = blockIdx.x * 8 + wave, NGW = gridDim.x * 8;
-    constexpr int I_IN = 32 * 512, I_SQ = 32 * 64, I_UP = 32 * 256, I_DN = 128 * 64, NITEMS = I_IN + 3 * I_SQ + I_UP + I_DN;
-    for (int it = gw; it < NITEMS; it += NGW) {
-        int r = it;
-        if (r < I_IN) { const int kb = r >> 9, nb = r & 511, n0 = nb * 32; transpose_item(p.w_in, DIN, n0 + (n0 >= 4096 ? 8 : 0), WIN, D, n0, kb * 64, scr, lane); continue; } r -= I_IN;
-        if (r < I_SQ) { const int kb = r >> 6, nb = r & 63; transpose_item(p.w_a, D, nb * 32, WA, D, nb * 32, kb * 64, scr, lane); continue; } r -= I_SQ;
-        if (r < I_SQ) { const int kb = r >> 6, nb = r & 63; transpose_item(p.w_b, D, nb * 32, WB, D, nb * 32, kb * 64, scr, lane); continue; } r -= I_SQ;
-        if (r < I_SQ) { const int kb = r >> 6, nb = r & 63; transpose_item(p.w_out, D, nb * 32, WOUT, D, nb * 32, kb * 64, scr, lane); continue; } r -= I_SQ;
-        if (r < I_UP) { const int kb = r >> 8, nb = r & 255; transpose_item(p.w_up, DFF, nb * 32, WUP, D, nb * 32, kb * 64, scr, lane); continue; } r -= I_UP;
-        { const int kb = r >> 6, nb = r & 63; transpose_item(p.w_dn, D, nb * 32, WDN, DFF, nb * 32, kb * 64, scr, lane); }
     }
     __syncthreads();
     bf16_t* XB = (bf16_t*)(p.ws + WS_XB); float* GATES = (float*)(p.ws + WS_GATES);
@@ -366,7 +456,7 @@
             for (int i = 0; i < 2; ++i) *(LAS u32x4*)(VR + prow * VRS + (i * 64 + pseg * 8) * 2) = pv[i]; }
         const float ig = pig, lf = plf;
         if (c + 1 < 32) prefetch(c + 1);
-        __syncthreads();
+        LDS_BAR();
         float a_t = 0.f, M_t = 0.f, wint = 1.f, mt = 0.f, decay = 1.f, m_new = 0.f;
         if (IS_ML) {
             float bt = lf;
@@ -407,7 +497,7 @@
                 kc[i] = (1.f - lbk) * sm_;
                 run += __logf(f); G[i] = run; }
             SM[tq * 128 + k] = run;
-            __syncthreads();
+            LDS_BAR();
             const float t0 = SM[k], t1 = SM[128 + k], t2 = SM[256 + k], t3 = SM[384 + k];
             const float pre = (tq > 0 ? t0 : 0.f) + (tq > 1 ? t1 : 0.f) + (tq > 2 ? t2 : 0.f);
             const float Gend = (t0 + t1) + (t2 + t3);
@@ -437,7 +527,7 @@
                 *(LAS unsigned*)(VT + (seg * 16 + 2 * e) * TS + sp * 4) = (x0[e] & 0xffffu) | (x1[e] << 16);
                 *(LAS unsigned*)(VT + (seg * 16 + 2 * e + 1) * TS + sp * 4) = (x0[e] >> 16) | (x1[e] & 0xffff0000u); }
         }
-        if (!IS_ML) __syncthreads();
+        if (!IS_ML) LDS_BAR();
         { const int tr = w >> 1;
 #pragma unroll
             for (int ti = 0; ti < 2; ++ti) { const int tc = (w & 1) * 2 + ti;
@@ -460,7 +550,7 @@
                     *(LAS unsigned short*)(P + t * TS + s * 2) = (unsigned short)(pk2(v, 0.f) & 0xffffu); }
             }
         }
-        __syncthreads();
+        LDS_BAR();
         if (!isden || w == 0) {
             bf16x8 Bv[2];
             if (isden) { const short one = (c16 == 0) ? (short)0x3F80 : (short)0;
@@ -515,7 +605,7 @@
                 if ((rb & 3) == 3) __builtin_amdgcn_sched_barrier(0); }
         }
         m_prev = m_new;
-        __syncthreads();
+        LDS_BAR();
     }
     if (IS_ML) {
         if (!isden) { float* Co = p.out + O_CP + (size_t)bh * 256 * 512 + sl * 128 + w * 16 + c16;
@@ -678,8 +768,8 @@
     __syncthreads();
     return it;
 }
-__device__ __forceinline__ void phase_rec(const Params& p, LAS unsigned char* lds) {
-    unsigned* ctr = (unsigned*)(p.ws + WS_CTL);
+__device__ __forceinline__ void phase_rec(const Params& p, LAS unsigned char* lds, int cbase) {
+    unsigned* ctr = (unsigned*)(p.ws + WS_CTL) + cbase;
     LAS int* slot = (LAS int*)(lds + LDS_BYTES - 16);
     if (RECMASK & 1) for (;;) { const int it = queue_next(ctr + 0, slot); if (it >= N_ML_CHAIN) break; chain_item<true>(p, lds, it / 5, it % 5); }
     if (RECMASK & 2) for (;;) { const int it = queue_next(ctr + 1, slot); if (it >= N_HG_CHAIN) break; chain_item<false>(p, lds, it >> 1, it & 1); }
@@ -732,13 +822,22 @@
 }
 
 template <bool WRITE_BF>
-__device__ __forceinline__ void phase_ln(const float* Z, const float* gam, const float* bet, float* OF, bf16_t* OBF) {
+__device__ __forceinline__ void phase_ln(const float* Z, const float* RT, const float* PT, const float* gam, const float* bet, float* OF, bf16_t* OBF) {
     const int lane = threadIdx.x & 63, gw = blockIdx.x * 8 + (threadIdx.x >> 6), NGW = gridDim.x * 8;
     for (int row = gw; row < NT; row += NGW) {
-        const f32x4* zr = (const f32x4*)(Z + (size_t)row * D);
         f32x4 v[8]; float s = 0.f;
-#pragma unroll
-        for (int j = 0; j < 8; ++j) { v[j] = zr[lane + 64 * j]; s += (v[j][0] + v[j][1]) + (v[j][2] + v[j][3]); }
+        if (row < NTP) { const f32x4* zr = (const f32x4*)(Z + (size_t)row * D);
+#pragma unroll
+            for (int j = 0; j < 8; ++j) v[j] = zr[lane + 64 * j]; }
+        else { const f32x4* rr = (const f32x4*)(RT + (size_t)(row - NTP) * D);
+#pragma unroll
+            for (int j = 0; j < 8; ++j) v[j] = rr[lane + 64 * j] * ALPHA;
+#pragma unroll
+            for (int sidx = 0; sidx < 8; ++sidx) { const f32x4* pr = (const f32x4*)(PT + ((size_t)sidx * NTS + (row - NTP)) * D);
+#pragma unroll
+                for (int j = 0; j < 8; ++j) v[j] += pr[lane + 64 * j]; } }
+#pragma unroll
+        for (int j = 0; j < 8; ++j) s += (v[j][0] + v[j][1]) + (v[j][2] + v[j][3]);
         const float mu = wave_sum(s) * (1.f / D); float s2 = 0.f;
 #pragma unroll
         for (int j = 0; j < 8; ++j) { v[j] -= mu; s2 += (v[j][0] * v[j][0] + v[j][1] * v[j][1]) + (v[j][2] * v[j][2] + v[j][3] * v[j][3]); }
@@ -755,30 +854,46 @@
 #ifndef PHMASK
 #define PHMASK 1023
 #endif
-#define PH_BEGIN(k) if ((k) > p.ph_lo && (k) < p.ph_hi) grid.sync(); if ((PHMASK & (1 << (k))) && (k) >= p.ph_lo && (k) < p.ph_hi)
+#ifndef PROBE_DUP
+#define PROBE_DUP -1
+#endif
+#define PH_BEGIN(k) if ((k) > p.ph_lo && (k) < p.ph_hi) xcd_barrier(xb); if ((PHMASK & (1 << (k))) && (k) >= p.ph_lo && (k) < p.ph_hi)
 __global__ void __launch_bounds__(512, 2) mega(Params p) {
     extern __shared__ __attribute__((aligned(16))) unsigned char shm[];
     LAS unsigned char* lds = (LAS unsigned char*)shm;
     cg::grid_group grid = cg::this_grid();
+    if (p.ph_lo < 0) grid.sync();
+    volatile LAS unsigned* xst = (volatile LAS unsigned*)(lds + LDS_BYTES - 32);
+    if (threadIdx.x == 0) { xst[0] = 0u; xst[1] = 0u; }
+    __syncthreads();
+    const XcdBarrier xb = xcd_barrier_post((unsigned*)(p.ws + WS_BAR), xst);
     PH_BEGIN(0) phase_prep(p, lds);
-    PH_BEGIN(1) { pg8::StaticOrder S; S.init(NT, NP, gridDim.x, blockIdx.x); pg8::Gemm g{(const bf16_t*)(p.ws + WS_XB), (const bf16_t*)(p.ws + WS_WIN), NT, NP, D};
+    PH_BEGIN(1) { pg8::StaticOrder S; S.init(NT, NP, D, gridDim.x, blockIdx.x); pg8::Gemm g{(const bf16_t*)(p.ws + WS_XB), (const bf16_t*)(p.ws + WS_WIN), NT, NP, D};
         pg8::EpiProj E{(bf16_t*)(p.ws + WS_PROJ), NP}; pg8::gemm_phase(lds, g, S, E); }
-    PH_BEGIN(2) phase_rec(p, lds);
+    PH_BEGIN(2) phase_rec(p, lds, 0);
     PH_BEGIN(3) phase_branch(p);
-    PH_BEGIN(4) { pg8::StaticOrder S; S.init(NT, D, gridDim.x, blockIdx.x);
+    PH_BEGIN(4) {
+        pg8::TailOrder S; S.init(D, gridDim.x, blockIdx.x);
         { pg8::Gemm g{(const bf16_t*)(p.ws + WS_BRA), (const bf16_t*)(p.ws + WS_WA), NT, D, D};
-            pg8::EpiMerge<0> E{(const bf16_t*)(p.ws + WS_PROJ), (float*)(p.ws + WS_TMP), (bf16_t*)(p.ws + WS_MRG)}; pg8::gemm_phase(lds, g, S, E); }
+            pg8::EpiMerge<0> E{(const bf16_t*)(p.ws + WS_PROJ), (float*)(p.ws + WS_TMP), (bf16_t*)(p.ws + WS_MRG), (float*)(p.ws + WS_PART)}; pg8::gemm_phase(lds, g, S, E); }
         __syncthreads();
         { pg8::Gemm g{(const bf16_t*)(p.ws + WS_BRB), (const bf16_t*)(p.ws + WS_WB), NT, D, D};
-            pg8::EpiMerge<1> E{(const bf16_t*)(p.ws + WS_PROJ), (float*)(p.ws + WS_TMP), (bf16_t*)(p.ws + WS_MRG)}; pg8::gemm_phase(lds, g, S, E); } }
-    PH_BEGIN(5) { pg8::StaticOrder S; S.init(NT, D, gridDim.x, blockIdx.x); pg8::Gemm g{(const bf16_t*)(p.ws + WS_MRG), (const bf16_t*)(p.ws + WS_WOUT), NT, D, D};
-        pg8::EpiRes E{p.xp, p.xs, NTP, (float*)(p.ws + WS_Z1)}; pg8::gemm_phase(lds, g, S, E); }
-    PH_BEGIN(6) phase_ln<true>((const float*)(p.ws + WS_Z1), p.ln1g, p.ln1b, (float*)(p.ws + WS_X1F), (bf16_t*)(p.ws + WS_X1B));
-    PH_BEGIN(7) { pg8::StaticOrder S; S.init(NT, DFF, gridDim.x, blockIdx.x); pg8::Gemm g{(const bf16_t*)(p.ws + WS_X1B), (const bf16_t*)(p.ws + WS_WUP), NT, DFF, D};
+            pg8::EpiMerge<1> E{(const bf16_t*)(p.ws + WS_PROJ), (float*)(p.ws + WS_TMP), (bf16_t*)(p.ws + WS_MRG), (float*)(p.ws + WS_PART)}; pg8::gemm_phase(lds, g, S, E); }
+        xcd_barrier(xb);
+        { const f32x4* tz = (const f32x4*)(p.ws + WS_PART); u32x2* mo = (u32x2*)((bf16_t*)(p.ws + WS_MRG) + (size_t)NTP * D);
+            for (int i = blockIdx.x * 512 + threadIdx.x; i < NTS * D / 4; i += gridDim.x * 512) { f32x4 v = tz[i];
+#pragma unroll
+                for (int sidx = 1; sidx < 16; ++sidx) v += tz[(size_t)sidx * (NTS * D / 4) + i];
+                u32x2 o; o.x = pk2(v[0], v[1]); o.y = pk2(v[2], v[3]); mo[i] = o; } }
+    }
+    PH_BEGIN(5) { pg8::TailOrder S; S.init(D, gridDim.x, blockIdx.x); pg8::Gemm g{(const bf16_t*)(p.ws + WS_MRG), (const bf16_t*)(p.ws + WS_WOUT), NT, D, D};
+        pg8::EpiRes E{p.xp, p.xs, NTP, (float*)(p.ws + WS_Z1), (float*)(p.ws + WS_PART)}; pg8::gemm_phase(lds, g, S, E); }
+    PH_BEGIN(6) phase_ln<true>((const float*)(p.ws + WS_Z1), p.xs, (const float*)(p.ws + WS_PART), p.ln1g, p.ln1b, (float*)(p.ws + WS_X1F), (bf16_t*)(p.ws + WS_X1B));
+    PH_BEGIN(7) { pg8::StaticOrder S; S.init(NT, DFF, D, gridDim.x, blockIdx.x); pg8::Gemm g{(const bf16_t*)(p.ws + WS_X1B), (const bf16_t*)(p.ws + WS_WUP), NT, DFF, D};
         pg8::EpiHid E{(bf16_t*)(p.ws + WS_HID), DFF}; pg8::gemm_phase(lds, g, S, E); }
-    PH_BEGIN(8) { pg8::StaticOrder S; S.init(NT, D, gridDim.x, blockIdx.x); pg8::Gemm g{(const bf16_t*)(p.ws + WS_HID), (const bf16_t*)(p.ws + WS_WDN), NT, D, DFF};
-        pg8::EpiRes E{(const float*)(p.ws + WS_X1F), (const float*)(p.ws + WS_X1F), NT, (float*)(p.ws + WS_Z2)}; pg8::gemm_phase(lds, g, S, E); }
-    PH_BEGIN(9) phase_ln<false>((const float*)(p.ws + WS_Z2), p.ln2g, p.ln2b, p.out + O_Y, nullptr);
+    PH_BEGIN(8) { pg8::TailOrder S; S.init(DFF, gridDim.x, blockIdx.x); pg8::Gemm g{(const bf16_t*)(p.ws + WS_HID), (const bf16_t*)(p.ws + WS_WDN), NT, D, DFF};
+        pg8::EpiRes E{(const float*)(p.ws + WS_X1F), (const float*)(p.ws + WS_X1F), NT, (float*)(p.ws + WS_Z2), (float*)(p.ws + WS_PART)}; pg8::gemm_phase(lds, g, S, E); }
+    PH_BEGIN(9) phase_ln<false>((const float*)(p.ws + WS_Z2), (const float*)(p.ws + WS_X1F) + (size_t)NTP * D, (const float*)(p.ws + WS_PART), p.ln2g, p.ln2b, p.out + O_Y, nullptr);
 }
 
 #ifndef MK_MULTI
@@ -797,11 +912,11 @@
         grid = cus;
     }
     if (grid < 0) return;
-    (void)hipMemsetAsync((char*)d_ws + WS_CTL, 0, 4096, stream);
+    (void)hipMemsetAsync((char*)d_ws + WS_CTL, 0, 32768, stream);
     Params p{};
     const float** pp = (const float**)&p;
     for (int i = 0; i < 21; ++i) pp[i] = (const float*)d_in[i];
-    p.out = (float*)d_out; p.ws = (unsigned char*)d_ws;
+    p.out = (float*)d_out; p.ws = (unsigned char*)d_ws; p.rep = 2;
 #if MK_MULTI
     for (int ph = 0; ph < N_PHASES; ++ph) { p.ph_lo = ph; p.ph_hi = ph + 1; hipLaunchKernelGGL(mega, dim3(grid), dim3(512), LDS_BYTES, stream, p); }
 #else
```

New measurement: 1.998 ms. 1.18x faster.
